# Kernel tuning notes

Hardware: AMD Instinct MI355X
Metric: run time of the kernel (lower is better)

## Reference

```python
import math
import jax
import jax.numpy as jnp
from jax import lax

D_MODEL = 2048
BATCH = 2
SEQ = 4096
DEPTH = 4

GRID_W = 64
CTX_LEN = 256
N_MIXERS = 4
NORM_EPS = 1e-6
D_FF = 4 * D_MODEL
N_ADA = 6
FNO_GROUPS = 4
GMLP_CHUNK = 128
GMLP_HEADS = 16
GMLP_WIDTH = D_MODEL
DIFF_HEADS = 8
DIFF_HEAD_DIM = D_MODEL // DIFF_HEADS // 2
DIFF_BLOCK_Q = 128
ROPE_THETA = 10000.0
GLA_HEADS = 4
GLA_DK = D_MODEL // 2
GLA_DV = D_MODEL
GLA_DK_HEAD = GLA_DK // GLA_HEADS
GLA_DV_HEAD = GLA_DV // GLA_HEADS
GLA_GATE_RANK = 16
GLA_TAU = 16.0
GLA_CHUNK = 64
GLA_IN = 2 * GLA_DK + 2 * GLA_DV + 2 * GLA_GATE_RANK


def _layer_count(kind):
    return len(range(kind, DEPTH, N_MIXERS))


def _rmsnorm(x, g, eps=NORM_EPS):
    xf = x.astype(jnp.float32)
    y = xf * lax.rsqrt(jnp.mean(xf * xf, axis=-1, keepdims=True) + eps)
    return (y * g.astype(jnp.float32)).astype(x.dtype)


def _layernorm(x, g, b, eps=1e-5):
    xf = x.astype(jnp.float32)
    mu = jnp.mean(xf, axis=-1, keepdims=True)
    xc = xf - mu
    var = jnp.mean(xc * xc, axis=-1, keepdims=True)
    return (xc * lax.rsqrt(var + eps) * g.astype(jnp.float32) + b.astype(jnp.float32)).astype(x.dtype)


def _modulate(x, g, shift, scale):
    return _rmsnorm(x, g) * (1 + scale) + shift


def _sq_relu_mlp(h, w_in, w_out):
    return jnp.square(jax.nn.relu(h @ w_in)) @ w_out


def fourier_mix(h, w_out):
    b, n, d = h.shape
    hg = h.astype(jnp.float32).reshape(b, n, FNO_GROUPS, d // FNO_GROUPS)
    f = jnp.fft.fftn(hg, axes=(1, 3), norm='ortho').real
    return f.reshape(b, n, d).astype(h.dtype) @ w_out


def chunk_gmlp(h, w_in, ln_g, ln_b, w_s, b_s, w_out):
    b, n, _ = h.shape
    z = jax.nn.gelu(h @ w_in, approximate=False)
    u, v = jnp.split(z, 2, axis=-1)
    v = _layernorm(v, ln_g, ln_b)
    vc = v.reshape(b, n // GMLP_CHUNK, GMLP_CHUNK, GMLP_HEADS, GMLP_WIDTH // GMLP_HEADS)
    s = jnp.einsum('hpq,bcqhe->bcphe', w_s, vc) + b_s.T[:, :, None]
    return (u * s.reshape(b, n, GMLP_WIDTH)) @ w_out


def _axial_rope(n, head_dim):
    rows = n // GRID_W
    row = jnp.broadcast_to(jnp.arange(rows)[:, None], (rows, GRID_W)).reshape(-1).astype(jnp.float32)
    col = jnp.broadcast_to(jnp.arange(GRID_W)[None, :], (rows, GRID_W)).reshape(-1).astype(jnp.float32)
    n_freq = head_dim // 4
    inv = ROPE_THETA ** (-jnp.arange(n_freq, dtype=jnp.float32) / n_freq)
    ang = jnp.concatenate([row[:, None] * inv, col[:, None] * inv], axis=-1)
    return jnp.cos(ang), jnp.sin(ang)


def _apply_rope(x, cos, sin):
    x1, x2 = jnp.split(x, 2, axis=-1)
    cos = cos.astype(x.dtype)
    sin = sin.astype(x.dtype)
    return jnp.concatenate([x1 * cos - x2 * sin, x1 * sin + x2 * cos], axis=-1)


def diff_attention(hx, hc, w_in, lam_vecs, subln_g, w_out, lam_init):
    b, n, d = hx.shape
    nh, hd = DIFF_HEADS, DIFF_HEAD_DIM

    def qkv(h):
        l = h.shape[1]
        q, k, v = jnp.split(h @ w_in, 3, axis=-1)
        q = q.reshape(b, l, nh, 2, hd).transpose(0, 2, 3, 1, 4)
        k = k.reshape(b, l, nh, 2, hd).transpose(0, 2, 3, 1, 4)
        v = v.reshape(b, l, nh, 2 * hd).transpose(0, 2, 1, 3)
        return q, k, v

    qx, kx, vx = qkv(hx)
    qc, kc, vc = qkv(hc)
    cos, sin = _axial_rope(n, hd)
    qx = _apply_rope(qx, cos, sin)
    kx = _apply_rope(kx, cos, sin)
    lam = (jnp.exp(jnp.sum(lam_vecs[0].astype(jnp.float32) * lam_vecs[1].astype(jnp.float32)))
           - jnp.exp(jnp.sum(lam_vecs[2].astype(jnp.float32) * lam_vecs[3].astype(jnp.float32)))
           + lam_init)
    scale = hd ** -0.5

    def attend(q, k, v):
        s = jnp.einsum('bhcqd,bhckd->bhcqk', q, k, preferred_element_type=jnp.float32) * scale
        p = jax.nn.softmax(s, axis=-1)
        a = p[:, :, 0] - lam * p[:, :, 1]
        return jnp.einsum('bhqk,bhkv->bhqv', a.astype(v.dtype), v)

    oc = attend(qc, kc, vc)
    k_all = jnp.concatenate([kx, kc], axis=3)
    v_all = jnp.concatenate([vx, vc], axis=2)
    nb = n // DIFF_BLOCK_Q
    q_blocks = jnp.moveaxis(qx.reshape(b, nh, 2, nb, DIFF_BLOCK_Q, hd), 3, 0)
    ox = lax.map(lambda qb: attend(qb, k_all, v_all), q_blocks)
    ox = jnp.moveaxis(ox, 0, 2).reshape(b, nh, n, 2 * hd)

    def finish(o):
        o = _rmsnorm(o, subln_g) * (1 - lam_init)
        return o.transpose(0, 2, 1, 3).reshape(b, o.shape[2], d) @ w_out

    return finish(ox), finish(oc)


def _gla_scan(q, k, v, g, s0):
    b, nh, l, _ = q.shape
    nc = l // GLA_CHUNK
    mask = jnp.tril(jnp.ones((GLA_CHUNK, GLA_CHUNK), dtype=bool))

    def to_chunks(t):
        return jnp.moveaxis(t.reshape(b, nh, nc, GLA_CHUNK, t.shape[-1]), 2, 0)

    def step(s, inp):
        qc, kc, vc, gc = inp
        bcum = jnp.cumsum(gc, axis=-2)
        blast = bcum[..., -1:, :]
        q_dec = qc * jnp.exp(bcum)
        k_inv = kc * jnp.exp(-bcum)
        k_tail = kc * jnp.exp(blast - bcum)
        att = jnp.where(mask, jnp.einsum('bhtd,bhsd->bhts', q_dec, k_inv), 0.0)
        o = jnp.einsum('bhtd,bhdv->bhtv', q_dec, s) + jnp.einsum('bhts,bhsv->bhtv', att, vc)
        s_new = jnp.exp(blast)[..., 0, :, None] * s + jnp.einsum('bhsd,bhsv->bhdv', k_tail, vc)
        return s_new, o

    s_final, o = lax.scan(step, s0, (to_chunks(q), to_chunks(k), to_chunks(v), to_chunks(g)))
    return jnp.moveaxis(o, 0, 2).reshape(b, nh, l, v.shape[-1]), s_final


def _gla_final_state(k, v, g):
    bcum = jnp.cumsum(g, axis=2)
    return jnp.einsum('bhsd,bhsv->bhdv', k * jnp.exp(bcum[:, :, -1:] - bcum), v)


def gla_mix(hx, hc, w_in, w_gate_up, b_gate, norm_g, w_out, need_ctx_out):
    b = hx.shape[0]
    splits = [GLA_DK, 2 * GLA_DK, 2 * GLA_DK + GLA_DV, 2 * GLA_DK + 2 * GLA_DV,
              2 * GLA_DK + 2 * GLA_DV + GLA_GATE_RANK]

    def project(h):
        l = h.shape[1]

        def heads(t, e):
            return t.reshape(b, l, GLA_HEADS, e).transpose(0, 2, 1, 3).astype(jnp.float32)

        q, k, v, r, gd_f, gd_b = jnp.split(h @ w_in, splits, axis=-1)

        def log_gate(gd, j):
            z = (gd @ w_gate_up[j] + b_gate[j]).astype(jnp.float32)
            return heads(jax.nn.log_sigmoid(z) / GLA_TAU, GLA_DK_HEAD)

        q = heads(q, GLA_DK_HEAD) * (GLA_DK_HEAD ** -0.5)
        return q, heads(k, GLA_DK_HEAD), heads(v, GLA_DV_HEAD), r, log_gate(gd_f, 0), log_gate(gd_b, 1)

    def flip(t):
        return jnp.flip(t, axis=2)

    def finish(o, r):
        o = _rmsnorm(o.astype(r.dtype), norm_g)
        l = o.shape[2]
        o = o.transpose(0, 2, 1, 3).reshape(b, l, GLA_DV)
        return (o * jax.nn.silu(r)) @ w_out

    qx, kx, vx, rx, gfx, gbx = project(hx)
    qc, kc, vc, rc, gfc, gbc = project(hc)
    zeros = jnp.zeros((b, GLA_HEADS, GLA_DK_HEAD, GLA_DV_HEAD), jnp.float32)
    if need_ctx_out:
        oc_f, sc_f = _gla_scan(qc, kc, vc, gfc, zeros)
        oc_b, sc_b = _gla_scan(flip(qc), flip(kc), flip(vc), flip(gbc), zeros)
        oc = finish(oc_f + flip(oc_b), rc)
    else:
        sc_f = _gla_final_state(kc, vc, gfc)
        sc_b = _gla_final_state(flip(kc), flip(vc), flip(gbc))
        oc = None
    ox_f, _ = _gla_scan(qx, kx, vx, gfx, sc_f)
    ox_b, _ = _gla_scan(flip(qx), flip(kx), flip(vx), flip(gbx), sc_b)
    return finish(ox_f + flip(ox_b), rx), oc


def setup_inputs(seed: int = 0) -> dict:
    key = jax.random.key(seed)
    keys = iter(jax.random.split(key, 32))
    f32 = jnp.float32
    d = D_MODEL

    def nrm(shape, scale):
        return jax.random.normal(next(keys), shape, f32) * scale

    def gain(shape):
        return 1.0 + 0.05 * jax.random.normal(next(keys), shape, f32)

    n_a, n_b, n_c, n_d = (_layer_count(m) for m in range(N_MIXERS))
    return {
        'x': nrm((BATCH, SEQ, d), 1.0),
        'c': nrm((BATCH, d), 1.0),
        'ctx': nrm((BATCH, CTX_LEN, d), 1.0),
        'c_ctx': nrm((d,), 1.0),
        'w_ada': nrm((DEPTH, d, N_ADA * d), 0.5 * d ** -0.5),
        'b_ada': nrm((DEPTH, N_ADA * d), 0.02),
        'g_norm_mix': gain((DEPTH, d)),
        'g_norm_ffn': gain((DEPTH, d)),
        'w_ffn_in': nrm((DEPTH, d, D_FF), d ** -0.5),
        'w_ffn_out': nrm((DEPTH, D_FF, d), D_FF ** -0.5),
        'g_final': gain((d,)),
        'fno_w_out': nrm((n_a, d, d), d ** -0.5),
        'gmlp_w_in': nrm((n_b, d, 2 * GMLP_WIDTH), d ** -0.5),
        'gmlp_ln_g': gain((n_b, GMLP_WIDTH)),
        'gmlp_ln_b': nrm((n_b, GMLP_WIDTH), 0.02),
        'gmlp_w_s': nrm((n_b, GMLP_HEADS, GMLP_CHUNK, GMLP_CHUNK), GMLP_CHUNK ** -0.5),
        'gmlp_b_s': gain((n_b, GMLP_HEADS, GMLP_CHUNK)),
        'gmlp_w_out': nrm((n_b, GMLP_WIDTH, d), GMLP_WIDTH ** -0.5),
        'diff_w_in': nrm((n_c, d, 3 * d), d ** -0.5),
        'diff_lambda': nrm((n_c, 4, DIFF_HEAD_DIM), 0.1),
        'diff_subln_g': gain((n_c, 2 * DIFF_HEAD_DIM)),
        'diff_w_out': nrm((n_c, d, d), d ** -0.5),
        'gla_w_in': nrm((n_d, d, GLA_IN), d ** -0.5),
        'gla_w_gate_up': nrm((n_d, 2, GLA_GATE_RANK, GLA_DK), GLA_GATE_RANK ** -0.5),
        'gla_b_gate': nrm((n_d, 2, GLA_DK), 0.1),
        'gla_norm_g': gain((n_d, GLA_DV_HEAD)),
        'gla_w_out': nrm((n_d, GLA_DV, d), GLA_DV ** -0.5),
    }


def reference(x, c, ctx, c_ctx, w_ada, b_ada, g_norm_mix, g_norm_ffn, w_ffn_in, w_ffn_out, g_final,
              fno_w_out, gmlp_w_in, gmlp_ln_g, gmlp_ln_b, gmlp_w_s, gmlp_b_s, gmlp_w_out,
              diff_w_in, diff_lambda, diff_subln_g, diff_w_out,
              gla_w_in, gla_w_gate_up, gla_b_gate, gla_norm_g, gla_w_out):
    silu_c = jax.nn.silu(c)
    silu_cc = jax.nn.silu(c_ctx)
    for i in range(DEPTH):
        kind, j = i % N_MIXERS, i // N_MIXERS
        last = i == DEPTH - 1
        mod_x = (silu_c @ w_ada[i] + b_ada[i])[:, None, :]
        mod_c = silu_cc @ w_ada[i] + b_ada[i]
        sh1, sc1, ga1, sh2, sc2, ga2 = jnp.split(mod_x, N_ADA, axis=-1)
        ch1, cs1, cg1, ch2, cs2, cg2 = jnp.split(mod_c, N_ADA, axis=-1)
        hx = _modulate(x, g_norm_mix[i], sh1, sc1)
        hc = _modulate(ctx, g_norm_mix[i], ch1, cs1)
        if kind == 0:
            ox, oc = fourier_mix(hx, fno_w_out[j]), fourier_mix(hc, fno_w_out[j])
        elif kind == 1:
            gp = (gmlp_w_in[j], gmlp_ln_g[j], gmlp_ln_b[j], gmlp_w_s[j], gmlp_b_s[j], gmlp_w_out[j])
            ox, oc = chunk_gmlp(hx, *gp), chunk_gmlp(hc, *gp)
        elif kind == 2:
            lam_init = 0.8 - 0.6 * math.exp(-0.3 * i)
            ox, oc = diff_attention(hx, hc, diff_w_in[j], diff_lambda[j], diff_subln_g[j],
                                    diff_w_out[j], lam_init)
        else:
            ox, oc = gla_mix(hx, hc, gla_w_in[j], gla_w_gate_up[j], gla_b_gate[j], gla_norm_g[j],
                             gla_w_out[j], not last)
        x = x + ga1 * ox
        x = x + ga2 * _sq_relu_mlp(_modulate(x, g_norm_ffn[i], sh2, sc2), w_ffn_in[i], w_ffn_out[i])
        if not last:
            ctx = ctx + cg1 * oc
            ctx = ctx + cg2 * _sq_relu_mlp(_modulate(ctx, g_norm_ffn[i], ch2, cs2), w_ffn_in[i], w_ffn_out[i])
    return _rmsnorm(x, g_final)
```

## Files before the change

kernel.hip:

```cpp
#include <hip/hip_runtime.h>
#include <math.h>
#include <stdio.h>
#include <stdint.h>
constexpr int D = 2048, BATCH = 2, SEQ = 4096, CTX = 256, RB = SEQ + CTX, M = BATCH * RB, DFF = 8192;
constexpr int NMOD = 6 * D;
constexpr int LDH = DFF + 64;
#define LAS __attribute__((address_space(3)))
#define GAS __attribute__((address_space(1)))
typedef unsigned short bf16_t;
typedef short bf16x8 __attribute__((ext_vector_type(8)));
typedef float f32x4 __attribute__((ext_vector_type(4)));
typedef float f32x2 __attribute__((ext_vector_type(2)));
typedef float f32x16 __attribute__((ext_vector_type(16)));
typedef unsigned u32x4 __attribute__((ext_vector_type(4)));
typedef unsigned u32x2 __attribute__((ext_vector_type(2)));
typedef short s16x4 __attribute__((ext_vector_type(4)));

__device__ __forceinline__ unsigned cvt_pk_bf16(float lo, float hi) { unsigned r; asm volatile("v_cvt_pk_bf16_f32 %0, %1, %2" : "=v"(r) : "v"(lo), "v"(hi)); return r; }
__device__ __forceinline__ float bf2f(unsigned short h) { return __uint_as_float((unsigned)h << 16); }
__device__ __forceinline__ float bflo(unsigned w) { return __uint_as_float(w << 16); }
__device__ __forceinline__ float bfhi(unsigned w) { return __uint_as_float(w & 0xffff0000u); }
#define LDS_WAIT() asm volatile("s_waitcnt lgkmcnt(0)" ::: "memory")
#define VM_WAIT() asm volatile("s_waitcnt vmcnt(0)" ::: "memory")

__device__ __forceinline__ int fresh_tid() { int t = threadIdx.x; asm volatile("" : "+v"(t)); return t; }
__device__ __forceinline__ int mrow_of_tile(int pm) { const int b = pm >= 17 ? 1 : 0; const int t = pm - 17 * b; return t == 16 ? 2 : b; }

namespace pg8 {
constexpr int BM = 256, BK = 64, HALF = 128, HTB = HALF * BK * 2, STAGE_BYTES = 8 * HTB, NXCD = 8, WGM = 8;
__host__ __device__ __forceinline__ int lds_byte(int r, int c) { const int st = (r >> 4) * 2 + (c >> 5), rr = r & 15, cc = c & 31, ob = rr * 64 + cc * 2; return st * 1024 + (ob ^ (((ob >> 9) & 1) << 5)); }
__host__ __device__ __forceinline__ void stage_rc(int b, int& R, int& C) { const int st = b / 1024, sb = b % 1024, swz = sb ^ (((sb >> 9) & 1) << 5); R = (st >> 1) * 16 + swz / 64; C = (st & 1) * 32 + (swz % 64) / 2; }
__host__ __device__ __forceinline__ int perm32(int rho) { const int n = rho >> 4, i = rho & 15; return 8 * (i >> 2) + 4 * n + (i & 3); }

struct Unit { int pm, pn, z; size_t aoff, boff; };
struct Gemm { const bf16_t* A; const bf16_t* Bt; int lda, ldb, K; };

__device__ __forceinline__ bool static_tile(int i, int G, int c, int nM, int nN, int& pm, int& pn) {
    const int nwg = nM * nN; const long L = (long)i * G + c; if (L >= nwg) return false;
    int wgid = (int)L; { const int q = nwg / NXCD, r = nwg % NXCD, xcd = wgid % NXCD, off = wgid / NXCD; wgid = (xcd < r ? xcd * (q + 1) : r * (q + 1) + (xcd - r) * q) + off; }
    const int nig = WGM * nN, gid = wgid / nig, fm = gid * WGM, gsz = (nM - fm) < WGM ? (nM - fm) : WGM;
    pm = fm + ((wgid % nig) % gsz); pn = (wgid % nig) / gsz; return true;
}
struct Sched2D {
    int nM, nN, G, c, lda, ldb, skip_ctx, rep = 1;
    __device__ __forceinline__ bool next(int i, Unit& u) const {
        int pm, pn; if (!static_tile(rep == 2 ? (i >> 1) : i, G, c, nM, nN, pm, pn)) return false;
        if (skip_ctx) pm += (pm >= 16) ? 1 : 0;
        u.pm = pm; u.pn = pn; u.z = (rep == 2) ? (i & 1) : 0; u.aoff = (size_t)pm * BM * lda * 2; u.boff = (size_t)pn * BM * ldb * 2; return true;
    }
};

template <class Epi, class Sched, bool ALIGN_EPI>
__device__ __forceinline__ void gemm_phase(LAS unsigned char* lds, const Gemm g, const Sched& S, const Epi& E) {
    const int tid = fresh_tid(), wid = __builtin_amdgcn_readfirstlane(tid >> 6), lane = tid & 63, wr = wid >> 2, wc = wid & 3, fr = lane & 15, fq = lane >> 4;
    const int nt = g.K / BK;
    unsigned voffA[2], voffB[2];
#pragma unroll
    for (int i = 0; i < 2; ++i) { int R, C; stage_rc(tid * 16 + i * 8192, R, C); const int Rb = Epi::PERM ? ((R & ~31) + perm32(R & 31)) : R;
        voffA[i] = (unsigned)(R * g.lda + C) * 2u; voffB[i] = (unsigned)(Rb * g.ldb + C) * 2u; }
    const size_t kstep = (size_t)(BK * 2);
    const size_t hstepA = (size_t)HALF * g.lda * 2, hstepB = (size_t)HALF * g.ldb * 2;
    const unsigned ldsw = (unsigned)wid * 1024u;
    const int aoff = lds_byte(wr * 64 + fr, fq * 8), boff = lds_byte(wc * 32 + fr, fq * 8);
#define PG8_SA(b, h) (((b) * 2 + (h)) * HTB)
#define PG8_SB(b, h) ((4 + (b) * 2 + (h)) * HTB)
#define PG8_STAGE(bufoff, gbase, voff) do { _Pragma("unroll") for (int _i = 0; _i < 2; ++_i) \
        __builtin_amdgcn_global_load_lds((const unsigned*)((const char*)(gbase) + (voff)[_i]), (LAS unsigned*)(lds + (bufoff) + ldsw + _i * 8192), 16, 0, 0); } while (0)
#define PG8_LDA(dst, b, h) do { _Pragma("unroll") for (int m = 0; m < 4; ++m) _Pragma("unroll") for (int k = 0; k < 2; ++k) dst[m][k] = *(const LAS bf16x8*)(lds + PG8_SA(b, h) + aoff + m * 2048 + k * 1024); } while (0)
#define PG8_LDB(dst, b, h) do { _Pragma("unroll") for (int n = 0; n < 2; ++n) _Pragma("unroll") for (int k = 0; k < 2; ++k) dst[n][k] = *(const LAS bf16x8*)(lds + PG8_SB(b, h) + boff + n * 2048 + k * 1024); } while (0)
#define PG8_MMA(ai, bj, At, Bt) do { __builtin_amdgcn_s_setprio(1); _Pragma("unroll") for (int m = 0; m < 4; ++m) _Pragma("unroll") for (int n = 0; n < 2; ++n) _Pragma("unroll") for (int k = 0; k < 2; ++k) \
        acc[ai][bj][m][n] = __builtin_amdgcn_mfma_f32_16x16x32_bf16(Bt[n][k], At[m][k], acc[ai][bj][m][n], 0, 0, 0); __builtin_amdgcn_s_setprio(0); } while (0)
#define PG8_WAIT_V(n) asm volatile("s_waitcnt vmcnt(" #n ")" ::: "memory")
#define PG8_WAIT_L(n) asm volatile("s_waitcnt lgkmcnt(" #n ")" ::: "memory")
#define PG8_BAR __builtin_amdgcn_s_barrier()
#define PG8_SCHED __builtin_amdgcn_sched_barrier(0)
    Unit cur, nxt; int ui = 0;
    if (!S.next(0, cur)) return;
    f32x4 acc[2][2][4][2];
#pragma unroll
    for (int a = 0; a < 2; ++a)
#pragma unroll
        for (int b = 0; b < 2; ++b)
#pragma unroll
            for (int m = 0; m < 4; ++m)
#pragma unroll
                for (int n = 0; n < 2; ++n) acc[a][b][m][n] = (f32x4){0.f, 0.f, 0.f, 0.f};
    bf16x8 At[4][2], B0[2][2], B1[2][2];
    const char* cA = (const char*)g.A + cur.aoff; const char* cB = (const char*)g.Bt + cur.boff;
    PG8_STAGE(PG8_SB(0, 0), cB, voffB); PG8_STAGE(PG8_SB(0, 1), cB + hstepB, voffB); PG8_STAGE(PG8_SA(0, 0), cA, voffA); PG8_STAGE(PG8_SA(0, 1), cA + hstepA, voffA);
    if (wr == 1) PG8_BAR;
    PG8_WAIT_V(2); PG8_BAR;
    PG8_STAGE(PG8_SB(1, 0), cB + kstep, voffB); PG8_STAGE(PG8_SA(1, 0), cA + kstep, voffA); PG8_STAGE(PG8_SB(1, 1), cB + hstepB + kstep, voffB);
    PG8_WAIT_V(6); PG8_BAR;
    for (;;) {
        const bool has_next = S.next(ui + 1, nxt);
        const char* nA = has_next ? (const char*)g.A + nxt.aoff : cA; const char* nB = has_next ? (const char*)g.Bt + nxt.boff : cB;
        for (int t = 0; t < nt; t += 2) {
            const bool last = (t == nt - 2);
            const char* a1 = cA + (size_t)(t + 1) * kstep;
            const char* a2 = last ? nA : cA + (size_t)(t + 2) * kstep; const char* b2 = last ? nB : cB + (size_t)(t + 2) * kstep;
            const char* a3 = a2 + kstep; const char* b3 = b2 + kstep;
            PG8_LDB(B0, 0, 0); PG8_LDB(B1, 0, 1); PG8_SCHED; PG8_LDA(At, 0, 0); PG8_STAGE(PG8_SA(1, 1), a1 + hstepA, voffA);
            PG8_WAIT_V(8); PG8_WAIT_L(0); PG8_BAR; PG8_MMA(0, 0, At, B0); PG8_MMA(0, 1, At, B1); PG8_BAR; PG8_SCHED;
            PG8_LDA(At, 0, 1); PG8_STAGE(PG8_SB(0, 0), b2, voffB); PG8_STAGE(PG8_SB(0, 1), b2 + hstepB, voffB); PG8_STAGE(PG8_SA(0, 0), a2, voffA);
            PG8_WAIT_V(8); PG8_WAIT_L(0); PG8_BAR; PG8_MMA(1, 0, At, B0); PG8_MMA(1, 1, At, B1); PG8_BAR; PG8_SCHED;
            PG8_LDB(B0, 1, 0); PG8_LDB(B1, 1, 1); PG8_SCHED; PG8_LDA(At, 1, 0); PG8_STAGE(PG8_SA(0, 1), a2 + hstepA, voffA);
            PG8_WAIT_V(8); PG8_WAIT_L(0); PG8_BAR; PG8_MMA(0, 0, At, B0); PG8_MMA(0, 1, At, B1); PG8_BAR; PG8_SCHED;
            PG8_LDA(At, 1, 1); PG8_STAGE(PG8_SB(1, 0), b3, voffB); PG8_STAGE(PG8_SB(1, 1), b3 + hstepB, voffB); PG8_STAGE(PG8_SA(1, 0), a3, voffA);
            PG8_WAIT_V(8); PG8_WAIT_L(0); PG8_BAR; PG8_MMA(1, 0, At, B0); PG8_MMA(1, 1, At, B1); PG8_BAR; PG8_SCHED;
        }
        if constexpr (ALIGN_EPI) { if (wr == 0) PG8_BAR; }
        E(acc, cur, wr, wc, fr, fq);
        if (!has_next) break;
#pragma unroll
        for (int a = 0; a < 2; ++a)
#pragma unroll
            for (int b = 0; b < 2; ++b)
#pragma unroll
                for (int m = 0; m < 4; ++m)
#pragma unroll
                    for (int n = 0; n < 2; ++n) acc[a][b][m][n] = (f32x4){0.f, 0.f, 0.f, 0.f};
        cur = nxt; cA = nA; cB = nB; ++ui;
        if constexpr (ALIGN_EPI) { if (wr == 1) PG8_BAR; }
    }
    PG8_WAIT_V(0);
    if constexpr (!ALIGN_EPI) { if (wr == 0) PG8_BAR; }
    PG8_BAR;
#undef PG8_SA
#undef PG8_SB
#undef PG8_STAGE
#undef PG8_LDA
#undef PG8_LDB
#undef PG8_MMA
#undef PG8_WAIT_V
#undef PG8_WAIT_L
#undef PG8_BAR
#undef PG8_SCHED
}

__device__ __forceinline__ f32x2 gelu_pk(f32x2 v) {
    const f32x2 av = __builtin_elementwise_abs(v), d = av * 0.2316418882f + 1.0f;
    f32x2 t; t.x = __builtin_amdgcn_rcpf(d.x); t.y = __builtin_amdgcn_rcpf(d.y);
    f32x2 q = t * 0.5307027145f + (-0.7265760135f); q = q * t + 0.7107068705f; q = q * t + (-0.142248368f); q = q * t + 0.127414796f; q = q * t;
    const f32x2 s = (v * v) * (-0.72134752044f);
    f32x2 e; e.x = __builtin_amdgcn_exp2f(s.x); e.y = __builtin_amdgcn_exp2f(s.y);
    const f32x2 m = v * (q * e), r = v - m;
    f32x2 o; o.x = v.x < 0.f ? m.x : r.x; o.y = v.y < 0.f ? m.y : r.y; return o;
}
template <int ACT> struct EpiBf16 {
    static constexpr bool PERM = true;
    bf16_t* O; int ldc; float scale;
    __device__ __forceinline__ void operator()(const f32x4 (&acc)[2][2][4][2], const Unit& u, int wr, int wc, int fr, int fq) const {
        const int row0 = u.pm * BM + wr * 64 + fr, col0 = u.pn * BM + wc * 32 + 8 * fq;
#pragma unroll
        for (int ai = 0; ai < 2; ++ai)
#pragma unroll
            for (int m = 0; m < 4; ++m) { bf16_t* rowp = O + (size_t)(row0 + ai * HALF + m * 16) * ldc + col0;
#pragma unroll
                for (int bj = 0; bj < 2; ++bj) { f32x4 v0 = acc[ai][bj][m][0], v1 = acc[ai][bj][m][1];
                    if (ACT == 2) { v0 = __builtin_elementwise_max(v0, (f32x4){0.f, 0.f, 0.f, 0.f}); v1 = __builtin_elementwise_max(v1, (f32x4){0.f, 0.f, 0.f, 0.f}); v0 = v0 * v0; v1 = v1 * v1; }
                    else { v0 = v0 * scale; v1 = v1 * scale; }
                    u32x4 w; w.x = cvt_pk_bf16(v0[0], v0[1]); w.y = cvt_pk_bf16(v0[2], v0[3]); w.z = cvt_pk_bf16(v1[0], v1[1]); w.w = cvt_pk_bf16(v1[2], v1[3]);
                    *(u32x4*)(rowp + bj * HALF) = w; } }
    }
};
struct EpiResid {
    static constexpr bool PERM = false;
    float* X; const float* gate;
    __device__ __forceinline__ void operator()(const f32x4 (&acc)[2][2][4][2], const Unit& u, int wr, int wc, int fr, int fq) const {
        const int row0 = u.pm * BM + wr * 64 + fr, col0 = u.pn * BM + wc * 32 + 4 * fq;
        const float* gp = gate + (size_t)mrow_of_tile(u.pm) * NMOD + col0; const float msk = u.z ? 0.f : 1.f;
        f32x4 gv[2][2];
#pragma unroll
        for (int bj = 0; bj < 2; ++bj)
#pragma unroll
            for (int n = 0; n < 2; ++n) gv[bj][n] = *(const f32x4*)(gp + bj * HALF + n * 16);
#pragma unroll
        for (int ai = 0; ai < 2; ++ai)
#pragma unroll
            for (int m = 0; m < 4; ++m) { float* rowp = X + (size_t)(row0 + ai * HALF + m * 16) * D + col0;
#pragma unroll
                for (int bj = 0; bj < 2; ++bj)
#pragma unroll
                    for (int n = 0; n < 2; ++n) { f32x4* p = (f32x4*)(rowp + bj * HALF + n * 16); *p = *p + gv[bj][n] * acc[ai][bj][m][n] * msk; } }
    }
};

template <bool STATS> struct EpiGeluStats {
    static constexpr bool PERM = true;
    bf16_t* O; int ldc; float* stats;
    __device__ __forceinline__ void operator()(const f32x4 (&acc)[2][2][4][2], const Unit& u, int wr, int wc, int fr, int fq) const {
        const int row0 = u.pm * BM + wr * 64 + fr, col0 = u.pn * BM + wc * 32 + 8 * fq;
        const bool st = STATS && (u.pn >= 8);
#pragma unroll
        for (int ai = 0; ai < 2; ++ai)
#pragma unroll
            for (int m = 0; m < 4; ++m) { const int row = row0 + ai * HALF + m * 16; bf16_t* rowp = O + (size_t)row * ldc + col0; float s = 0.f, q = 0.f;
#pragma unroll
                for (int bj = 0; bj < 2; ++bj) { f32x4 v0 = acc[ai][bj][m][0], v1 = acc[ai][bj][m][1];
                    f32x2 a = gelu_pk((f32x2){v0[0], v0[1]}), b = gelu_pk((f32x2){v0[2], v0[3]}), c = gelu_pk((f32x2){v1[0], v1[1]}), d = gelu_pk((f32x2){v1[2], v1[3]});
                    s += (a.x + a.y) + (b.x + b.y) + (c.x + c.y) + (d.x + d.y);
                    q += (a.x * a.x + a.y * a.y) + (b.x * b.x + b.y * b.y) + (c.x * c.x + c.y * c.y) + (d.x * d.x + d.y * d.y);
                    u32x4 w; w.x = cvt_pk_bf16(a.x, a.y); w.y = cvt_pk_bf16(b.x, b.y); w.z = cvt_pk_bf16(c.x, c.y); w.w = cvt_pk_bf16(d.x, d.y);
                    *(u32x4*)(rowp + bj * HALF) = w; }
                if (st) { s += __shfl_xor(s, 16); s += __shfl_xor(s, 32); q += __shfl_xor(q, 16); q += __shfl_xor(q, 32);
                    if (fq == 0) *(f32x2*)(stats + (((size_t)row * 8 + (u.pn - 8)) * 4 + wc) * 2) = (f32x2){s, q}; } }
    }
};
struct SchedChan {
    int G, c;
    __device__ __forceinline__ bool next(int i, Unit& u) const {
        const int L = i * G + c; if (L >= 544) return false;
        int b, g, pm, pn, ctx;
        if (L < 512) { ctx = 0; pn = L & 15; pm = (L >> 4) & 3; g = (L >> 6) & 3; b = L >> 8; }
        else { const int r = L - 512; ctx = 1; pn = 0; pm = r & 3; g = (r >> 2) & 3; b = r >> 4; }
        u.pm = pm; u.pn = pn; u.z = b | (g << 1) | (ctx << 3);
        u.aoff = (size_t)pm * BM * 512 * 2;
        u.boff = ((size_t)(b * RB + (ctx ? SEQ : pn * BM)) * D + g * 512) * 2;
        return true;
    }
};
struct EpiChan {
    static constexpr bool PERM = true;
    bf16_t* PB; bf16_t* PBc;
    __device__ __forceinline__ void operator()(const f32x4 (&acc)[2][2][4][2], const Unit& u, int wr, int wc, int fr, int fq) const {
        const int b = u.z & 1, g = (u.z >> 1) & 3, ctx = u.z >> 3;
        const int ldc = ctx ? 512 : LDH;
        bf16_t* base = (ctx ? PBc + (size_t)b * 2048 * 512 : PB + (size_t)b * 2048 * LDH) + (size_t)(g * 512 + (u.pm & 1) * 256) * ldc + (u.pm >> 1) * (ctx ? 256 : 4096) + u.pn * BM;
        const int row0 = wr * 64 + fr, col0 = wc * 32 + 8 * fq;
#pragma unroll
        for (int ai = 0; ai < 2; ++ai)
#pragma unroll
            for (int m = 0; m < 4; ++m) { bf16_t* rowp = base + (size_t)(row0 + ai * HALF + m * 16) * ldc + col0;
#pragma unroll
                for (int bj = 0; bj < 2; ++bj) { const f32x4 v0 = acc[ai][bj][m][0], v1 = acc[ai][bj][m][1];
                    u32x4 w; w.x = cvt_pk_bf16(v0[0], v0[1]); w.y = cvt_pk_bf16(v0[2], v0[3]); w.z = cvt_pk_bf16(v1[0], v1[1]); w.w = cvt_pk_bf16(v1[2], v1[3]);
                    *(u32x4*)(rowp + bj * HALF) = w; } }
    }
};
struct SchedPosL {
    int G, c, rep = 1;
    __device__ __forceinline__ bool next(int i, Unit& u) const {
        int pm, pn; if (!static_tile(rep == 2 ? (i >> 1) : i, G, c, 32, 8, pm, pn)) return false;
        const int b = pm >> 4; pm &= 15;
        u.pm = b * 17 + pm; u.pn = pn; u.z = b; u.aoff = (size_t)pm * BM * LDH * 2; u.boff = ((size_t)b * 2048 + pn * BM) * LDH * 2; return true;
    }
};
struct SchedPosC {
    int G, c;
    __device__ __forceinline__ bool next(int i, Unit& u) const {
        const int L = i * G + (G - 1 - c); if (L >= 16) return false;
        const int b = L >> 3, pn = L & 7;
        u.pm = b * 17 + 16; u.pn = pn; u.z = b; u.aoff = 0; u.boff = ((size_t)b * 2048 + pn * BM) * 512 * 2; return true;
    }
};

struct EpiQKV {
    static constexpr bool PERM = true;
    bf16_t* O; const float* rope;
    __device__ __forceinline__ void operator()(const f32x4 (&acc)[2][2][4][2], const Unit& u, int wr, int wc, int fr, int fq) const {
        const int rloc = wr * 64 + fr, col0 = u.pn * BM + wc * 32 + 8 * fq;
        const int mr = mrow_of_tile(u.pm); const bool dorope = (u.pn < 16) && (mr != 2);
        const int b = u.pm >= 17 ? 1 : 0, t0 = (u.pm - 17 * b) * BM; const int i0 = wc * 16 + 4 * fq;
        const float qs = (u.pn < 8) ? 0.12751743074602448f : 1.f;
#pragma unroll
        for (int ai = 0; ai < 2; ++ai)
#pragma unroll
            for (int m = 0; m < 4; ++m) { const int rl = rloc + ai * HALF + m * 16; bf16_t* rowp = O + (size_t)(u.pm * BM + rl) * 6144 + col0;
                f32x4 cs = {1.f, 1.f, 1.f, 1.f}, sn = {0.f, 0.f, 0.f, 0.f};
                if (dorope) { const int pos = t0 + rl; cs = *(const f32x4*)(rope + (size_t)pos * 64 + i0); sn = *(const f32x4*)(rope + (size_t)4096 * 64 + (size_t)pos * 64 + i0); }
                cs = cs * qs; sn = sn * qs;
#pragma unroll
                for (int bj = 0; bj < 2; ++bj) { const f32x4 v0 = acc[ai][bj][m][0], v1 = acc[ai][bj][m][1];
                    const float e0 = v0[0] * cs[0] - v0[1] * sn[0], o0 = v0[0] * sn[0] + v0[1] * cs[0];
                    const float e1 = v0[2] * cs[1] - v0[3] * sn[1], o1 = v0[2] * sn[1] + v0[3] * cs[1];
                    const float e2 = v1[0] * cs[2] - v1[1] * sn[2], o2 = v1[0] * sn[2] + v1[1] * cs[2];
                    const float e3 = v1[2] * cs[3] - v1[3] * sn[3], o3 = v1[2] * sn[3] + v1[3] * cs[3];
                    u32x4 w; w.x = cvt_pk_bf16(e0, o0); w.y = cvt_pk_bf16(e1, o1); w.z = cvt_pk_bf16(e2, o2); w.w = cvt_pk_bf16(e3, o3);
                    *(u32x4*)(rowp + bj * HALF) = w; } }
    }
};

struct EpiGla {
    static constexpr bool PERM = true;
    bf16_t* O; float* GD;
    __device__ __forceinline__ void operator()(const f32x4 (&acc)[2][2][4][2], const Unit& u, int wr, int wc, int fr, int fq) const {
        const int row0 = u.pm * BM + wr * 64 + fr, col0 = u.pn * BM + wc * 32 + 8 * fq;
        const bool gd = (u.pn == 24) && (wc == 0);
#pragma unroll
        for (int ai = 0; ai < 2; ++ai)
#pragma unroll
            for (int m = 0; m < 4; ++m) { const int row = row0 + ai * HALF + m * 16; bf16_t* rowp = O + (size_t)row * 6400 + col0;
#pragma unroll
                for (int bj = 0; bj < 2; ++bj) { const f32x4 v0 = acc[ai][bj][m][0], v1 = acc[ai][bj][m][1];
                    u32x4 w; w.x = cvt_pk_bf16(v0[0], v0[1]); w.y = cvt_pk_bf16(v0[2], v0[3]); w.z = cvt_pk_bf16(v1[0], v1[1]); w.w = cvt_pk_bf16(v1[2], v1[3]);
                    *(u32x4*)(rowp + bj * HALF) = w;
                    if (bj == 0 && gd) { *(f32x4*)(GD + (size_t)row * 32 + 8 * fq) = v0; *(f32x4*)(GD + (size_t)row * 32 + 8 * fq + 4) = v1; } } }
    }
};

struct SchedCtxSplit {
    int nN, KS, G, c, lda, ldb, kpiece;
    __device__ __forceinline__ bool next(int i, Unit& u) const {
        const int L = i * G + c; if (L >= 2 * nN * KS) return false;
        const int ks = L / (2 * nN), rem = L % (2 * nN), bt = rem / nN, pn = rem % nN;
        u.pm = bt ? 33 : 16; u.pn = pn; u.z = ks | (bt << 8);
        u.aoff = ((size_t)u.pm * BM * lda + (size_t)ks * kpiece) * 2; u.boff = ((size_t)pn * BM * ldb + (size_t)ks * kpiece) * 2; return true;
    }
};
struct EpiPartial {
    static constexpr bool PERM = false;
    float* PB;
    __device__ __forceinline__ void operator()(const f32x4 (&acc)[2][2][4][2], const Unit& u, int wr, int wc, int fr, int fq) const {
        const int ks = u.z & 255, bt = u.z >> 8;
        float* base = PB + ((size_t)ks * 512 + bt * 256 + wr * 64 + fr) * D + u.pn * BM + wc * 32 + 4 * fq;
#pragma unroll
        for (int ai = 0; ai < 2; ++ai)
#pragma unroll
            for (int m = 0; m < 4; ++m) { float* rowp = base + (size_t)(ai * HALF + m * 16) * D;
#pragma unroll
                for (int bj = 0; bj < 2; ++bj)
#pragma unroll
                    for (int n = 0; n < 2; ++n) *(f32x4*)(rowp + bj * HALF + n * 16) = acc[ai][bj][m][n]; }
    }
};
}

#define XB_TMO      128
#define XB_XCNT(j)  (256  + 64 * (j))
#define XB_XSUB(j)  (1280 + 64 * (j))
#define XB_XGEN(j)  (2304 + 64 * (j))
#define XB_TOP      3328
#define XB_TOPGEN   3392
#define XCD_BAR_WORDS 3456
#define XB_SPIN_CAP (1u << 18)
__device__ __forceinline__ unsigned xb_ld(unsigned* p)              { return __hip_atomic_load(p, __ATOMIC_RELAXED, __HIP_MEMORY_SCOPE_AGENT); }
__device__ __forceinline__ unsigned xb_add(unsigned* p, unsigned v) { return __hip_atomic_fetch_add(p, v, __ATOMIC_RELAXED, __HIP_MEMORY_SCOPE_AGENT); }
__device__ __forceinline__ unsigned xb_xcc_id() { return (unsigned)__builtin_amdgcn_s_getreg((3 << 11) | 20) & 0xFu; }
#define XB_SPIN(cond, bar) do { unsigned _sp = 0; while (cond) { __builtin_amdgcn_s_sleep(1); \
    if ((++_sp & 255u) == 0u) { if (xb_ld(&(bar)[XB_TMO])) break; if (_sp > XB_SPIN_CAP) { atomicAdd(&(bar)[XB_TMO], 1u); break; } } } } while (0)
struct XcdBarrier { unsigned* bar; unsigned x; volatile LAS unsigned* st; };
__device__ __forceinline__ XcdBarrier xcd_barrier_post(unsigned* bar, volatile LAS unsigned* st) {
    XcdBarrier b; b.bar = bar; b.x = xb_xcc_id(); b.st = st;
    if (threadIdx.x == 0) (void)xb_add(&bar[XB_XCNT(b.x)], 1u);
    return b;
}
__device__ __forceinline__ void xcd_barrier_complete(unsigned* bar, unsigned x, unsigned& nloc, unsigned& nx) {
    const unsigned G = gridDim.x * gridDim.y * gridDim.z;
    unsigned sum, cnt, mine, sp = 0u;
    for (;;) {
        sum = 0u; cnt = 0u; mine = 0u;
#pragma unroll
        for (unsigned j = 0; j < 16; ++j) { const unsigned c = xb_ld(&bar[XB_XCNT(j)]); sum += c; cnt += (c > 0u) ? 1u : 0u; mine = (j == x) ? c : mine; }
        if (sum == G) break;
        __builtin_amdgcn_s_sleep(1);
        if ((++sp & 255u) == 0u) { if (xb_ld(&bar[XB_TMO])) break; if (sp > XB_SPIN_CAP) { atomicAdd(&bar[XB_TMO], 1u); break; } }
    }
    nloc = mine > 0u ? mine : 1u; nx = cnt > 0u ? cnt : 1u;
}
__device__ __forceinline__ void xcd_barrier(const XcdBarrier& b) {
    asm volatile("s_waitcnt vmcnt(0)" ::: "memory");
    __syncthreads();
    if (threadIdx.x == 0) {
        unsigned* bar = b.bar;
        __builtin_amdgcn_s_waitcnt(0);
        unsigned nloc = b.st[0], nx = b.st[1];
        if (nloc == 0u) { xcd_barrier_complete(bar, b.x, nloc, nx); b.st[0] = nloc; b.st[1] = nx; }
        const unsigned old = xb_add(&bar[XB_XSUB(b.x)], 1u);
        const unsigned gen = old / nloc;
        if (old + 1u == (gen + 1u) * nloc) {
            __builtin_amdgcn_fence(__ATOMIC_RELEASE, "agent");
            asm volatile("s_waitcnt vmcnt(0)" ::: "memory");
            const unsigned og = xb_add(&bar[XB_TOP], 1u);
            const unsigned tg = og / nx;
            if (og + 1u == (tg + 1u) * nx) xb_add(&bar[XB_TOPGEN], 1u);
            else XB_SPIN(xb_ld(&bar[XB_TOPGEN]) == tg, bar);
            __builtin_amdgcn_fence(__ATOMIC_ACQUIRE, "agent");
            xb_add(&bar[XB_XGEN(b.x)], 1u);
            asm volatile("s_waitcnt vmcnt(0)" ::: "memory");
        } else {
            XB_SPIN(xb_ld(&bar[XB_XGEN(b.x)]) == gen, bar);
            __builtin_amdgcn_fence(__ATOMIC_ACQUIRE, "agent");
            asm volatile("s_waitcnt vmcnt(0)" ::: "memory");
        }
    }
    __syncthreads();
}
constexpr size_t MiB = 1u << 20;
constexpr size_t WS_CTL = 0, CTL_ZERO_BYTES = 4 * MiB;
constexpr size_t WS_MOD = 1 * MiB;
constexpr size_t WS_WIN_T = 4 * MiB;
constexpr size_t WS_WOUT_T = WS_WIN_T + 128 * MiB;
constexpr size_t WS_FNO_T = WS_WOUT_T + 130 * MiB;
constexpr size_t WS_GMIN_T = WS_FNO_T + 8 * MiB;
constexpr size_t WS_GMOUT_T = WS_GMIN_T + 16 * MiB;
constexpr size_t WS_DFIN_T = WS_GMOUT_T + 8 * MiB;
constexpr size_t WS_DFOUT_T = WS_DFIN_T + 24 * MiB;
constexpr size_t WS_GLIN_T = WS_DFOUT_T + 8 * MiB;
constexpr size_t WS_GLOUT_T = WS_GLIN_T + 25 * MiB;
constexpr size_t WS_TC = WS_GLOUT_T + 8 * MiB;
constexpr size_t WS_PT = WS_TC + 1 * MiB;
constexpr size_t WS_PC = WS_PT + 65 * MiB;
constexpr size_t WS_ROPE = WS_PC + 1 * MiB;
constexpr size_t WS_GMWS = WS_ROPE + 2 * MiB;
constexpr size_t WS_XR = WS_GMWS + 1 * MiB;
constexpr size_t WS_H = WS_XR + 68 * MiB;
constexpr size_t WS_BIG = WS_H + 34 * MiB;
constexpr size_t WS_A2 = WS_BIG + 138 * MiB;
constexpr size_t WS_F1 = WS_A2 + 34 * MiB;
constexpr size_t WS_F2 = WS_F1 + 68 * MiB;
constexpr size_t WS_LNS = WS_F1;
constexpr size_t WS_G1 = WS_F2 + 68 * MiB;
constexpr size_t WS_NAIVE = WS_G1 + 128 * MiB;
constexpr size_t WS_END_MK = WS_NAIVE;

constexpr int NWAVES = 8;
constexpr int RING_BYTES = 131072, LDS_BYTES = 163840, MISC_OFF = LDS_BYTES - 1024;

struct Args { const float* in[27]; float* out; unsigned char* ws; int ph_lo, ph_hi, li, pad; };

struct Frame {
    LAS unsigned char* lds; volatile LAS unsigned* MISC; unsigned* ctl;
    int tid, lane, wave, vcu, G;
};
__device__ __forceinline__ float wave_sum(float v) {
#pragma unroll
    for (int o = 1; o < 64; o <<= 1) v += __shfl_xor(v, o);
    return v;
}
__device__ __forceinline__ unsigned f2bf(float f) { unsigned u = __float_as_uint(f); return (u + 0x7fffu + ((u >> 16) & 1u)) >> 16; }
__device__ __forceinline__ unsigned pk2(float lo, float hi) { return f2bf(lo) | (f2bf(hi) << 16); }

template <int MAP>
__device__ __forceinline__ void transpose_item(const float* W, int K, int N, bf16_t* WT, int ldt, LAS float* scr, int item, int lane) {
    const int nblk = (N + 63) / 64, kb = item / nblk, nb = item % nblk, k0 = 64 * kb, n0 = 64 * nb;
    const int c4 = (lane & 15) * 4; const bool cok = n0 + c4 < N;
#pragma unroll 8
    for (int i = 0; i < 16; ++i) { const int kk = 4 * i + (lane >> 4); f32x4 v = {0.f, 0.f, 0.f, 0.f}; if (cok) v = *(const f32x4*)(W + (size_t)(k0 + kk) * N + n0 + c4);
        LAS float* d = scr + kk * 65 + c4; d[0] = v.x; d[1] = v.y; d[2] = v.z; d[3] = v.w; }
    LDS_WAIT(); asm volatile("" ::: "memory");
    const int c = lane & 7;
#pragma unroll
    for (int j = 0; j < 8; ++j) { const int n = (lane >> 3) + 8 * j; const LAS float* s = scr + (8 * c) * 65 + n;
        u32x4 o; o.x = pk2(s[0 * 65], s[1 * 65]); o.y = pk2(s[2 * 65], s[3 * 65]); o.z = pk2(s[4 * 65], s[5 * 65]); o.w = pk2(s[6 * 65], s[7 * 65]);
        int nn = n0 + n;
        if (nn < N) {
            if (MAP == 1) { if (nn < 4096) { const int blk = nn >> 7, w = nn & 127, sgn = w >> 6, i2 = w & 63; nn = blk * 128 + 2 * i2 + sgn; } }
            *(u32x4*)(WT + (size_t)nn * ldt + k0 + 8 * c) = o; } }
    LDS_WAIT(); asm volatile("" ::: "memory");
}
template <int MAP>
__device__ __forceinline__ void transpose_all(Frame& F, const float* W, int K, int N, bf16_t* WT, int ldt = 0) {
    const int f_tid = fresh_tid(), f_lane = f_tid & 63, f_wave = __builtin_amdgcn_readfirstlane(f_tid >> 6); (void)f_lane; (void)f_wave;
    if (ldt == 0) ldt = K;
    LAS float* scr = (LAS float*)(F.lds + f_wave * 16896);
    const int gw = F.vcu * NWAVES + f_wave, NGW = F.G * NWAVES, nitems = (K / 64) * ((N + 63) / 64);
    for (int it = gw; it < nitems; it += NGW) transpose_item<MAP>(W, K, N, WT, ldt, scr, it, f_lane);
}

template <int MAP = 0>
__device__ __forceinline__ void transpose_part(Frame& F, const float* W, int K, int N, bf16_t* WT, int ldt, int part, int nparts) {
    const int f_tid = fresh_tid(), f_lane = f_tid & 63, f_wave = __builtin_amdgcn_readfirstlane(f_tid >> 6);
    LAS float* scr = (LAS float*)(F.lds + f_wave * 16896);
    const int nitems = (K / 64) * ((N + 63) / 64);
    for (int it = part * NWAVES + f_wave; it < nitems; it += nparts * NWAVES) transpose_item<MAP>(W, K, N, WT, ldt, scr, it, f_lane);
}

__device__ __forceinline__ void phase_prologue(Frame& F, const Args& a) {
    const int f_tid = fresh_tid(), f_lane = f_tid & 63, f_wave = __builtin_amdgcn_readfirstlane(f_tid >> 6); (void)f_lane; (void)f_wave;
    unsigned char* ws = a.ws;
    const int gw = F.vcu * NWAVES + f_wave, NGW = F.G * NWAVES, lane = f_lane;
    {
        float* XR = (float*)(ws + WS_XR);
        for (int row = gw; row < M; row += NGW) {
            const int b = row >= RB ? 1 : 0, t = row - b * RB;
            const float* src = t < SEQ ? a.in[0] + (size_t)(b * SEQ + t) * D : a.in[2] + (size_t)(b * CTX + (t - SEQ)) * D;
            const f32x4* s4 = (const f32x4*)src + lane; f32x4* d4 = (f32x4*)(XR + (size_t)row * D) + lane;
#pragma unroll
            for (int j = 0; j < 8; ++j) d4[64 * j] = s4[64 * j];
        }
    }
    if (F.vcu < 192) {
        float* MOD = (float*)(ws + WS_MOD);
        const float* c = a.in[1]; const float* cc = a.in[3]; const float* wa = a.in[4]; const float* ba = a.in[5];
        const int l = F.vcu / 48, jg = F.vcu % 48, col = jg * 256 + 4 * lane, w = f_wave;
        const float* wp = wa + ((size_t)l * D + w * 256) * NMOD + col;
        f32x4 a0 = {0.f, 0.f, 0.f, 0.f}, a1 = a0, a2 = a0;
#pragma unroll 8
        for (int k = 0; k < 256; ++k) {
            const f32x4 wv = *(const f32x4*)(wp + (size_t)k * NMOD);
            const int kk = w * 256 + k;
            float c0 = c[kk], c1 = c[D + kk], c2 = cc[kk];
            c0 = c0 / (1.f + __expf(-c0)); c1 = c1 / (1.f + __expf(-c1)); c2 = c2 / (1.f + __expf(-c2));
            a0 = a0 + wv * c0; a1 = a1 + wv * c1; a2 = a2 + wv * c2;
        }
        LAS float* part = (LAS float*)F.lds;
        *(LAS f32x4*)(part + (w * 3 + 0) * 256 + 4 * lane) = a0; *(LAS f32x4*)(part + (w * 3 + 1) * 256 + 4 * lane) = a1; *(LAS f32x4*)(part + (w * 3 + 2) * 256 + 4 * lane) = a2;
        __syncthreads();
        for (int i = f_tid; i < 768; i += NWAVES * 64) { const int r = i >> 8, cj = i & 255; float sacc = ba[(size_t)l * NMOD + jg * 256 + cj];
#pragma unroll
            for (int ww = 0; ww < 8; ++ww) sacc += part[(ww * 3 + r) * 256 + cj];
            MOD[((size_t)l * 3 + r) * NMOD + jg * 256 + cj] = sacc; }
        __syncthreads();
    }
    transpose_all<0>(F, a.in[8], D, DFF, (bf16_t*)(ws + WS_WIN_T));
    transpose_all<0>(F, a.in[9], DFF, D, (bf16_t*)(ws + WS_WOUT_T), LDH);
    transpose_all<0>(F, a.in[11], D, D, (bf16_t*)(ws + WS_FNO_T));
    transpose_all<0>(F, a.in[12], D, 4096, (bf16_t*)(ws + WS_GMIN_T));
    transpose_all<1>(F, a.in[18], D, 6144, (bf16_t*)(ws + WS_DFIN_T));
    transpose_all<0>(F, a.in[21], D, D, (bf16_t*)(ws + WS_DFOUT_T));
    transpose_all<0>(F, a.in[22], D, 6176, (bf16_t*)(ws + WS_GLIN_T));
    transpose_all<0>(F, a.in[26], D, D, (bf16_t*)(ws + WS_GLOUT_T));
    {
        u32x4* z = (u32x4*)((bf16_t*)(ws + WS_GLIN_T) + (size_t)6176 * D);
        const int n16 = 224 * D * 2 / 16;
        for (int i = gw * 64 + lane; i < n16; i += NGW * 64) z[i] = (u32x4){0u, 0u, 0u, 0u};
    }
    {
        bf16_t* TC = (bf16_t*)(ws + WS_TC); bf16_t* PT = (bf16_t*)(ws + WS_PT); bf16_t* PC = (bf16_t*)(ws + WS_PC);
        const int gt = gw * 64 + lane, NT = NGW * 64;
        for (int i = gt; i < 4096 * 8192 / 8; i += NT) {
            const int k = i >> 10, j0 = (i & 1023) * 8; const bool isn = j0 >= 4096; const int n0 = j0 & 4095; unsigned w[4];
#pragma unroll
            for (int e = 0; e < 8; e += 2) { float s0, c0, s1, c1; sincospif((float)((k * (n0 + e)) & 4095) * (1.f / 2048.f), &s0, &c0); sincospif((float)((k * (n0 + e + 1)) & 4095) * (1.f / 2048.f), &s1, &c1);
                w[e >> 1] = isn ? pk2(-s0, -s1) : pk2(c0, c1); }
            *(u32x4*)(PT + (size_t)k * LDH + j0) = (u32x4){w[0], w[1], w[2], w[3]};
        }
        for (int i = gt; i < 1024 * 512 / 8; i += NT) {
            const int r = i >> 6, c0 = (i & 63) * 8; const bool isn = r >= 512; const int rr = r & 511; unsigned w[4];
#pragma unroll
            for (int e = 0; e < 8; e += 2) { float s0, cc0, s1, cc1; sincospif((float)((rr * (c0 + e)) & 511) * (1.f / 256.f), &s0, &cc0); sincospif((float)((rr * (c0 + e + 1)) & 511) * (1.f / 256.f), &s1, &cc1);
                w[e >> 1] = isn ? pk2(s0, s1) : pk2(cc0, cc1); }
            *(u32x4*)(TC + (size_t)r * 512 + c0) = (u32x4){w[0], w[1], w[2], w[3]};
        }
        for (int i = gt; i < 256 * 512 / 8; i += NT) {
            const int k = i >> 6, j0 = (i & 63) * 8; const bool isn = j0 >= 256; const int n0 = j0 & 255; unsigned w[4];
#pragma unroll
            for (int e = 0; e < 8; e += 2) { float s0, c0, s1, c1; sincospif((float)((k * (n0 + e)) & 255) * (1.f / 128.f), &s0, &c0); sincospif((float)((k * (n0 + e + 1)) & 255) * (1.f / 128.f), &s1, &c1);
                w[e >> 1] = isn ? pk2(-s0, -s1) : pk2(c0, c1); }
            *(u32x4*)(PC + (size_t)k * 512 + j0) = (u32x4){w[0], w[1], w[2], w[3]};
        }
        {
            float* rc = (float*)(ws + WS_ROPE); float* rs = rc + 4096 * 64;
            for (int i = gt; i < 4096 * 64; i += NT) { const int pos = i >> 6, j = i & 63; const float inv = powf(10000.f, -(float)(j & 31) * (1.f / 32.f));
                const float ang = (float)(j < 32 ? (pos >> 6) : (pos & 63)) * inv; float sn, cs; sincosf(ang, &sn, &cs); rc[i] = cs; rs[i] = sn; }
        }
        const float* wsf = a.in[15]; bf16_t* wsb = (bf16_t*)(ws + WS_GMWS);
        for (int i = gt; i < 16 * 128 * 128 / 8; i += NT) { const f32x4 x0 = *(const f32x4*)(wsf + (size_t)i * 8), x1 = *(const f32x4*)(wsf + (size_t)i * 8 + 4);
            *(u32x4*)(wsb + (size_t)i * 8) = (u32x4){pk2(x0.x, x0.y), pk2(x0.z, x0.w), pk2(x1.x, x1.y), pk2(x1.z, x1.w)}; }
    }
}

__device__ __forceinline__ void phase_modulate(Frame& F, float* X, const float* g, const float* shift, const float* scale, bf16_t* H, bool skip_ctx, const float* pend = nullptr, int pend_ks = 0, const float* pgate = nullptr) {
    const int f_tid = fresh_tid(), f_lane = f_tid & 63, f_wave = __builtin_amdgcn_readfirstlane(f_tid >> 6); (void)f_lane; (void)f_wave;
    const int gw = F.vcu * NWAVES + f_wave, NGW = F.G * NWAVES, lane = f_lane;
    for (int row = gw; row < M; row += NGW) {
        const int mr = mrow_of_tile(row >> 8);
        if (skip_ctx && mr == 2) continue;
        f32x4* xr = (f32x4*)(X + (size_t)row * D) + lane;
        f32x4 v[8]; float s = 0.f;
#pragma unroll
        for (int j = 0; j < 8; ++j) v[j] = xr[64 * j];
        if (pend && mr == 2) {
            const int b = row >= RB ? 1 : 0, cr = b * 256 + (row - b * RB - SEQ);
            f32x4 ps[8];
#pragma unroll
            for (int j = 0; j < 8; ++j) ps[j] = (f32x4){0.f, 0.f, 0.f, 0.f};
            for (int ks = 0; ks < pend_ks; ++ks) { const f32x4* pp = (const f32x4*)(pend + ((size_t)ks * 512 + cr) * D) + lane;
#pragma unroll
                for (int j = 0; j < 8; ++j) ps[j] = ps[j] + pp[64 * j]; }
            const f32x4* pg4 = (const f32x4*)(pgate + (size_t)2 * NMOD) + lane;
#pragma unroll
            for (int j = 0; j < 8; ++j) { v[j] = v[j] + pg4[64 * j] * ps[j]; xr[64 * j] = v[j]; }
        }
#pragma unroll
        for (int j = 0; j < 8; ++j) s += (v[j].x * v[j].x + v[j].y * v[j].y) + (v[j].z * v[j].z + v[j].w * v[j].w);
        const float r = rsqrtf(wave_sum(s) * (1.f / D) + 1e-6f);
        const f32x4* g4 = (const f32x4*)g + lane; const f32x4* sc4 = (const f32x4*)(scale + (size_t)mr * NMOD) + lane; const f32x4* sh4 = (const f32x4*)(shift + (size_t)mr * NMOD) + lane;
        u32x2* o8 = (u32x2*)(H + (size_t)row * D) + lane;
#pragma unroll
        for (int j = 0; j < 8; ++j) { const f32x4 o = v[j] * r * g4[64 * j] * (sc4[64 * j] + 1.f) + sh4[64 * j];
            u32x2 w; w.x = cvt_pk_bf16(o.x, o.y); w.y = cvt_pk_bf16(o.z, o.w); o8[64 * j] = w; }
    }
}
__device__ __forceinline__ void phase_final(Frame& F, const float* X, const float* g, float* out) {
    const int f_tid = fresh_tid(), f_lane = f_tid & 63, f_wave = __builtin_amdgcn_readfirstlane(f_tid >> 6); (void)f_lane; (void)f_wave;
    const int gw = F.vcu * NWAVES + f_wave, NGW = F.G * NWAVES, lane = f_lane;
    for (int orow = gw; orow < BATCH * SEQ; orow += NGW) {
        const int b = orow >> 12, t = orow & 4095;
        const f32x4* xr = (const f32x4*)(X + (size_t)(b * RB + t) * D) + lane;
        f32x4 v[8]; float s = 0.f;
#pragma unroll
        for (int j = 0; j < 8; ++j) { v[j] = xr[64 * j]; s += (v[j].x * v[j].x + v[j].y * v[j].y) + (v[j].z * v[j].z + v[j].w * v[j].w); }
        const float r = rsqrtf(wave_sum(s) * (1.f / D) + 1e-6f);
        const f32x4* g4 = (const f32x4*)g + lane; f32x4* o4 = (f32x4*)(out + (size_t)orow * D) + lane;
#pragma unroll
        for (int j = 0; j < 8; ++j) o4[64 * j] = v[j] * r * g4[64 * j];
    }
}

__device__ __forceinline__ void phase_spatial(Frame& F, const bf16_t* Z, const float* LNS, const float* ln_g, const float* ln_b, const bf16_t* WsB, const float* b_s, bf16_t* OUT) {
    const int f_tid = fresh_tid(), f_lane = f_tid & 63, f_wave = __builtin_amdgcn_readfirstlane(f_tid >> 6); (void)f_lane; (void)f_wave;
    LAS bf16_t* VT = (LAS bf16_t*)(F.lds); LAS float* S = (LAS float*)(F.lds + 36864); LAS float* ST = (LAS float*)(F.lds + 104448);
    const int tid = f_tid, lane = f_lane, w = f_wave, l32 = lane & 31, hi = lane >> 5;
    for (int unit = F.vcu; unit < 68 * 16; unit += F.G) {
        const int chunk = unit >> 4, h = unit & 15; const int row0 = chunk * 128;
        if (tid < 128) { float sm = 0.f, sq = 0.f; const f32x2* pp = (const f32x2*)(LNS + (size_t)(row0 + tid) * 64);
#pragma unroll
            for (int j = 0; j < 32; ++j) { const f32x2 t = pp[j]; sm += t.x; sq += t.y; }
            const float mu = sm * (1.f / 2048.f); const float var = sq * (1.f / 2048.f) - mu * mu;
            ST[tid * 2] = mu; ST[tid * 2 + 1] = rsqrtf(fmaxf(var, 0.f) + 1e-5f); }
        __syncthreads();
#pragma unroll
        for (int i = 0; i < 4; ++i) { const int idx = tid + 512 * i, q = idx >> 4, e8 = (idx & 15) * 8;
            const u32x4 raw = *(const u32x4*)(Z + (size_t)(row0 + q) * 4096 + 2048 + h * 128 + e8);
            const float mu = ST[q * 2], rs = ST[q * 2 + 1];
            const f32x4 g0 = *(const f32x4*)(ln_g + h * 128 + e8), g1 = *(const f32x4*)(ln_g + h * 128 + e8 + 4), b0 = *(const f32x4*)(ln_b + h * 128 + e8), b1 = *(const f32x4*)(ln_b + h * 128 + e8 + 4);
            float v[8] = {bflo(raw.x), bfhi(raw.x), bflo(raw.y), bfhi(raw.y), bflo(raw.z), bfhi(raw.z), bflo(raw.w), bfhi(raw.w)};
            const float gg[8] = {g0.x, g0.y, g0.z, g0.w, g1.x, g1.y, g1.z, g1.w}, bb[8] = {b0.x, b0.y, b0.z, b0.w, b1.x, b1.y, b1.z, b1.w};
#pragma unroll
            for (int j = 0; j < 8; ++j) { const float o = (v[j] - mu) * rs * gg[j] + bb[j]; VT[(e8 + j) * 136 + q] = (bf16_t)f2bf(o); } }
        __syncthreads();
        const int pt = w >> 1, et0 = (w & 1) * 2;
        f32x16 acc0 = {}, acc1 = {};
        const bf16_t* Ap = WsB + ((size_t)h * 128 + pt * 32 + l32) * 128 + hi * 8;
#pragma unroll
        for (int ks = 0; ks < 8; ++ks) {
            const bf16x8 af = *(const bf16x8*)(Ap + ks * 16);
            const bf16x8 b0 = *(const LAS bf16x8*)(VT + (et0 * 32 + l32) * 136 + ks * 16 + hi * 8);
            const bf16x8 b1 = *(const LAS bf16x8*)(VT + ((et0 + 1) * 32 + l32) * 136 + ks * 16 + hi * 8);
            acc0 = __builtin_amdgcn_mfma_f32_32x32x16_bf16(af, b0, acc0, 0, 0, 0);
            acc1 = __builtin_amdgcn_mfma_f32_32x32x16_bf16(af, b1, acc1, 0, 0, 0);
        }
#pragma unroll
        for (int r = 0; r < 16; ++r) { const int p = pt * 32 + (r & 3) + 8 * (r >> 2) + 4 * hi; const float bs = b_s[h * 128 + p];
            S[p * 132 + et0 * 32 + l32] = acc0[r] + bs; S[p * 132 + (et0 + 1) * 32 + l32] = acc1[r] + bs; }
        __syncthreads();
#pragma unroll
        for (int i = 0; i < 4; ++i) { const int idx = tid + 512 * i, p = idx >> 4, e8 = (idx & 15) * 8;
            const u32x4 raw = *(const u32x4*)(Z + (size_t)(row0 + p) * 4096 + h * 128 + e8);
            const LAS float* sp = S + p * 132 + e8;
            u32x4 o; o.x = cvt_pk_bf16(bflo(raw.x) * sp[0], bfhi(raw.x) * sp[1]); o.y = cvt_pk_bf16(bflo(raw.y) * sp[2], bfhi(raw.y) * sp[3]);
            o.z = cvt_pk_bf16(bflo(raw.z) * sp[4], bfhi(raw.z) * sp[5]); o.w = cvt_pk_bf16(bflo(raw.w) * sp[6], bfhi(raw.w) * sp[7]);
            *(u32x4*)(OUT + (size_t)(row0 + p) * D + h * 128 + e8) = o; }
        __syncthreads();
    }
}

__device__ __forceinline__ void phase_lnstats(Frame& F, const bf16_t* Z, float* LNS) {
    const int f_tid = fresh_tid(), f_lane = f_tid & 63, f_wave = __builtin_amdgcn_readfirstlane(f_tid >> 6); (void)f_lane; (void)f_wave;
    const int gw = F.vcu * NWAVES + f_wave, NGW = F.G * NWAVES, lane = f_lane;
    for (int row = gw; row < M; row += NGW) {
        const u32x4* zr = (const u32x4*)(Z + (size_t)row * 4096 + 2048) + lane; float s = 0.f, q = 0.f;
#pragma unroll
        for (int j = 0; j < 4; ++j) { const u32x4 r = zr[64 * j]; const float v[8] = {bflo(r.x), bfhi(r.x), bflo(r.y), bfhi(r.y), bflo(r.z), bfhi(r.z), bflo(r.w), bfhi(r.w)};
#pragma unroll
            for (int e = 0; e < 8; ++e) { s += v[e]; q += v[e] * v[e]; } }
        s = wave_sum(s); q = wave_sum(q);
        if (lane < 32) *(f32x2*)(LNS + (size_t)row * 64 + lane * 2) = lane == 0 ? (f32x2){s, q} : (f32x2){0.f, 0.f};
    }
}
namespace attn2 {
using bf16 = unsigned short;
constexpr float THR2 = 11.5f;
#define KSWZ(row, colB) ((row) * 256 + ((colB) ^ (((row) & 7) << 4)))
#define SBAR() __builtin_amdgcn_sched_barrier(0)
__device__ __forceinline__ int crow(int r, int hi) { return (r & 3) + 8 * (r >> 2) + 4 * hi; }
__device__ __forceinline__ unsigned cvtpk(float lo, float hi) { unsigned r; asm volatile("v_cvt_pk_bf16_f32 %0, %1, %2" : "=v"(r) : "v"(lo), "v"(hi)); return r; }
__device__ __forceinline__ int v_rd_base(int lane) { return ((lane & 3) << 3) | (((lane >> 2) & 3) << 6) | (((lane >> 4) & 1) << 5) | (((lane >> 5) & 1) << 8); }
constexpr int v_rd_off(int d0, int ks, int half) { return (d0 >> 2) * 16384 + (d0 & 3) * 512 + ks * 4096 + half * 2048; }
template <int OFF> __device__ __forceinline__ s16x4 tr_read(int vb) {
  s16x4 r; asm volatile("ds_read_b64_tr_b16 %0, %1 offset:%2" : "=&v"(r) : "v"(vb), "i"(OFF) : "memory"); return r;
}
#define TRD(D0, HF, A0, A1, A2, A3) do { A0 = tr_read<v_rd_off(D0, 2 * HF, 0)>(vb); A1 = tr_read<v_rd_off(D0, 2 * HF, 1)>(vb); A2 = tr_read<v_rd_off(D0, 2 * HF + 1, 0)>(vb); A3 = tr_read<v_rd_off(D0, 2 * HF + 1, 1)>(vb); } while (0)
#define PVM(OD, A0, A1, A2, A3) do { OD = __builtin_amdgcn_mfma_f32_32x32x16_bf16(paA, (bf16x8){A0[0], A0[1], A0[2], A0[3], A1[0], A1[1], A1[2], A1[3]}, OD, 0, 0, 0); \
    OD = __builtin_amdgcn_mfma_f32_32x32x16_bf16(paB, (bf16x8){A2[0], A2[1], A2[2], A2[3], A3[0], A3[1], A3[2], A3[3]}, OD, 0, 0, 0); } while (0)
#define LW(n) do { asm volatile("s_waitcnt lgkmcnt(" #n ")" ::: "memory"); SBAR(); } while (0)
template <int HF> __device__ __forceinline__ void pv_all(f32x16* o, int vb, bf16x8 paA, bf16x8 paB) {
  s16x4 a0, a1, a2, a3, b0, b1, b2, b3;
  TRD(0, HF, a0, a1, a2, a3); TRD(1, HF, b0, b1, b2, b3); LW(4); PVM(o[0], a0, a1, a2, a3); SBAR();
  TRD(2, HF, a0, a1, a2, a3); LW(4); PVM(o[1], b0, b1, b2, b3); SBAR();
  TRD(3, HF, b0, b1, b2, b3); LW(4); PVM(o[2], a0, a1, a2, a3); SBAR();
  TRD(4, HF, a0, a1, a2, a3); LW(4); PVM(o[3], b0, b1, b2, b3); SBAR();
  TRD(5, HF, b0, b1, b2, b3); LW(4); PVM(o[4], a0, a1, a2, a3); SBAR();
  TRD(6, HF, a0, a1, a2, a3); LW(4); PVM(o[5], b0, b1, b2, b3); SBAR();
  TRD(7, HF, b0, b1, b2, b3); LW(4); PVM(o[6], a0, a1, a2, a3); SBAR();
  LW(0); PVM(o[7], b0, b1, b2, b3); SBAR();
}
#undef TRD
#undef PVM
#undef LW
__device__ __forceinline__ void unit(const bf16* __restrict__ Qb, const bf16* __restrict__ Kb, const bf16* __restrict__ Vb, bf16* __restrict__ Ob, int seq, float lam, const float* __restrict__ gsub, LAS unsigned char* lds) {
  const int tid = fresh_tid(), wid = __builtin_amdgcn_readfirstlane(tid >> 6), lane = tid & 63, r32 = lane & 31, hi = lane >> 5, comp = wid >> 2, wq = wid & 3;
  lam = __int_as_float(__builtin_amdgcn_readfirstlane(__float_as_int(lam)));
  LAS float* wsf = (LAS float*)(lds + 131072) + wid * 64;
  float m_reg = -1e30f, l_reg = 0.f; f32x16 o[8] = {}; bf16x8 qr[8];
  { const bf16* Qw = Qb + (long)(wq * 32 + r32) * 6144 + comp * 128 + hi * 8;
#pragma unroll
    for (int d0 = 0; d0 < 8; ++d0) qr[d0] = *reinterpret_cast<const bf16x8*>(Qw + d0 * 16); }
  const int mat = wid >> 1; const bf16* sbase = (mat < 2) ? Kb + mat * 128 : Vb + (mat - 2) * 128;
  const int rstep1 = (mat < 2) ? 4 * 6144 : 0, rstepV2 = (mat < 2) ? 0 : 4 * 6144, rstepV4 = (mat < 2) ? 0 : 16 * 6144;
#define SOFF(i) (s0 + (unsigned)((i) * rstep1 + (((i) >> 1) & 1) * rstepV2 + (((i) >> 2) & 1) * rstepV4 + ((i) & 1) * dodd))
#define ISSUE(t, buf) do { const int ln_ = fresh_tid() & 63; unsigned s0; int dodd;     \
    if (mat < 2) { const int ce = ((ln_ & 15) ^ (ln_ >> 4)) * 8; s0 = (unsigned)(((wid & 1) * 32 + (ln_ >> 4)) * 6144 + ce); dodd = (ce & 32) ? -32 : 32; } \
    else { s0 = (unsigned)(((wid & 1) * 32 + ((ln_ >> 4) & 1) * 8 + ((ln_ >> 2) & 3)) * 6144 + (ln_ >> 5) * 32 + (ln_ & 3) * 8); dodd = 64; } \
    const bf16* _s = sbase + (long)(t) * 64 * 6144; _Pragma("unroll") for (int _i = 0; _i < 8; ++_i) \
    __builtin_amdgcn_global_load_lds((const unsigned*)(_s + SOFF(_i)), (LAS unsigned*)(lds + (buf) * 65536 + wid * 8192 + _i * 1024), 16, 0, 0); } while (0)
  int kbase[4];
#pragma unroll
  for (int q = 0; q < 4; ++q) kbase[q] = r32 * 256 + ((q * 32 + hi * 16) ^ ((r32 & 7) << 4));
  const int NT = seq >> 6;
  ISSUE(0, 0); asm volatile("s_waitcnt vmcnt(0)" ::: "memory"); __syncthreads();
  if (comp == 0) {
  for (int j = 0; j < NT; ++j) {
    const int buf = j & 1;
    if (j + 1 < NT) ISSUE(j + 1, buf ^ 1);
    const LAS unsigned char* Ks = lds + buf * 65536 + comp * 16384;
    const int vb = (int)(uintptr_t)(lds + buf * 65536 + 32768) + v_rd_base(lane);
#pragma unroll
    for (int hf = 0; hf < 2; ++hf) {
      f32x16 p = {};
#pragma unroll
      for (int d0 = 0; d0 < 8; ++d0) { const bf16x8 b0 = *reinterpret_cast<const LAS bf16x8*>(Ks + kbase[d0 & 3] + (d0 >> 2) * 128 + hf * 8192);
        p = __builtin_amdgcn_mfma_f32_32x32x16_bf16(b0, qr[d0], p, 0, 0, 0); }
      float pmax = p[0];
#pragma unroll
      for (int r = 1; r < 16; ++r) pmax = fmaxf(pmax, p[r]);
      { auto rr = __builtin_amdgcn_permlane32_swap(__float_as_uint(pmax), __float_as_uint(pmax), false, false); pmax = fmaxf(__uint_as_float(rr[0]), __uint_as_float(rr[1])); }
      float mn, alpha;
      if (__builtin_expect(__all(pmax - m_reg <= THR2), 1)) { mn = m_reg; alpha = 1.f; }
      else { mn = fmaxf(m_reg, pmax); alpha = __builtin_amdgcn_exp2f(m_reg - mn); m_reg = mn; }
      float ps = 0.f;
#pragma unroll
      for (int r = 0; r < 16; ++r) { p[r] = __builtin_amdgcn_exp2f(p[r] - mn); ps += p[r]; }
      { auto rr = __builtin_amdgcn_permlane32_swap(__float_as_uint(ps), __float_as_uint(ps), false, false); ps = __uint_as_float(rr[0]) + __uint_as_float(rr[1]); }
      l_reg = l_reg * alpha + ps;
      bf16x8 paA, paB;
#define PK4(P, BASE, OUT) do { unsigned a0 = cvtpk(P[BASE + 0], P[BASE + 1]), a1 = cvtpk(P[BASE + 2], P[BASE + 3]);   \
      unsigned b0_ = cvtpk(P[BASE + 4], P[BASE + 5]), b1_ = cvtpk(P[BASE + 6], P[BASE + 7]);                              \
      auto r0 = __builtin_amdgcn_permlane32_swap(a0, b0_, false, false); auto r1 = __builtin_amdgcn_permlane32_swap(a1, b1_, false, false); \
      u32x4 w_ = {r0[0], r1[0], r0[1], r1[1]}; OUT = *reinterpret_cast<bf16x8*>(&w_); } while (0)
      PK4(p, 0, paA); PK4(p, 8, paB);
#undef PK4
      if (__any(alpha < 1.f)) { if (hi == 0) wsf[r32] = alpha; asm volatile("s_waitcnt lgkmcnt(0)" ::: "memory");
#pragma unroll
        for (int d = 0; d < 8; ++d)
#pragma unroll
          for (int r = 0; r < 16; ++r) o[d][r] *= wsf[crow(r, hi)]; }
      if (hf == 0) pv_all<0>(o, vb, paA, paB); else pv_all<1>(o, vb, paA, paB);
    }
    asm volatile("s_waitcnt vmcnt(0)" ::: "memory"); __syncthreads();
  }
  } else {
  for (int j = 0; j < NT; ++j) {
    const int buf = j & 1;
    if (j + 1 < NT) ISSUE(j + 1, buf ^ 1);
    const LAS unsigned char* Ks = lds + buf * 65536 + comp * 16384;
    const int vb = (int)(uintptr_t)(lds + buf * 65536 + 32768) + v_rd_base(lane);
    {
      f32x16 p0 = {}, p1 = {};
#pragma unroll
      for (int d0 = 0; d0 < 8; ++d0) { const bf16x8 b0 = *reinterpret_cast<const LAS bf16x8*>(Ks + kbase[d0 & 3] + (d0 >> 2) * 128), b1 = *reinterpret_cast<const LAS bf16x8*>(Ks + kbase[d0 & 3] + (d0 >> 2) * 128 + 8192);
        p0 = __builtin_amdgcn_mfma_f32_32x32x16_bf16(b0, qr[d0], p0, 0, 0, 0); p1 = __builtin_amdgcn_mfma_f32_32x32x16_bf16(b1, qr[d0], p1, 0, 0, 0); }
      float pmax = p0[0];
#pragma unroll
      for (int r = 1; r < 16; ++r) pmax = fmaxf(pmax, p0[r]);
#pragma unroll
      for (int r = 0; r < 16; ++r) pmax = fmaxf(pmax, p1[r]);
      { auto rr = __builtin_amdgcn_permlane32_swap(__float_as_uint(pmax), __float_as_uint(pmax), false, false); pmax = fmaxf(__uint_as_float(rr[0]), __uint_as_float(rr[1])); }
      float mn, alpha;
      if (__builtin_expect(__all(pmax - m_reg <= THR2), 1)) { mn = m_reg; alpha = 1.f; }
      else { mn = fmaxf(m_reg, pmax); alpha = __builtin_amdgcn_exp2f(m_reg - mn); m_reg = mn; }
#define PK4(P, BASE, OUT) do { unsigned a0 = cvtpk(P[BASE + 0], P[BASE + 1]), a1 = cvtpk(P[BASE + 2], P[BASE + 3]);   \
      unsigned b0_ = cvtpk(P[BASE + 4], P[BASE + 5]), b1_ = cvtpk(P[BASE + 6], P[BASE + 7]);                              \
      auto r0 = __builtin_amdgcn_permlane32_swap(a0, b0_, false, false); auto r1 = __builtin_amdgcn_permlane32_swap(a1, b1_, false, false); \
      u32x4 w_ = {r0[0], r1[0], r0[1], r1[1]}; OUT = *reinterpret_cast<bf16x8*>(&w_); } while (0)
      float ps = 0.f; bf16x8 pa0, pa1, pa2, pa3;
#pragma unroll
      for (int r = 0; r < 16; ++r) { p0[r] = __builtin_amdgcn_exp2f(p0[r] - mn); ps += p0[r]; }
      PK4(p0, 0, pa0); PK4(p0, 8, pa1); SBAR();
#pragma unroll
      for (int r = 0; r < 16; ++r) { p1[r] = __builtin_amdgcn_exp2f(p1[r] - mn); ps += p1[r]; }
      PK4(p1, 0, pa2); PK4(p1, 8, pa3);
      { auto rr = __builtin_amdgcn_permlane32_swap(__float_as_uint(ps), __float_as_uint(ps), false, false); ps = __uint_as_float(rr[0]) + __uint_as_float(rr[1]); }
      l_reg = l_reg * alpha + ps;
#undef PK4
      if (__any(alpha < 1.f)) { if (hi == 0) wsf[r32] = alpha; asm volatile("s_waitcnt lgkmcnt(0)" ::: "memory");
#pragma unroll
        for (int d = 0; d < 8; ++d)
#pragma unroll
          for (int r = 0; r < 16; ++r) o[d][r] *= wsf[crow(r, hi)]; }
      pv_all<0>(o, vb, pa0, pa1); pv_all<1>(o, vb, pa2, pa3);
    }
    asm volatile("s_waitcnt vmcnt(0)" ::: "memory"); __syncthreads();
  }
  }
#undef ISSUE
#undef SOFF
  if (hi == 0) wsf[r32] = l_reg; asm volatile("s_waitcnt lgkmcnt(0)" ::: "memory");
  LAS float* X = (LAS float*)(lds + wq * 32768);
  if (comp == 1) {
#pragma unroll
    for (int r = 0; r < 16; ++r) { const float ri = __builtin_amdgcn_rcpf(wsf[crow(r, hi)]);
#pragma unroll
      for (int d = 0; d < 8; ++d) X[crow(r, hi) * 256 + d * 32 + r32] = o[d][r] * ri; }
  }
  __syncthreads();
  if (comp == 0) {
#pragma unroll
    for (int r = 0; r < 16; ++r) { const float ri = __builtin_amdgcn_rcpf(wsf[crow(r, hi)]);
#pragma unroll
      for (int d = 0; d < 8; ++d) { LAS float* xp = X + crow(r, hi) * 256 + d * 32 + r32; *xp = o[d][r] * ri - lam * (*xp); } }
    asm volatile("s_waitcnt lgkmcnt(0)" ::: "memory");
    const int row = lane >> 1, half = lane & 1; const LAS float* xr = X + row * 256 + half * 128; float ssq = 0.f;
#pragma unroll 8
    for (int i = 0; i < 32; ++i) { const f32x4 v = *(const LAS f32x4*)(xr + ((i + row) & 31) * 4); ssq += (v.x * v.x + v.y * v.y) + (v.z * v.z + v.w * v.w); }
    ssq += __shfl_xor(ssq, 1);
    const float sc = rsqrtf(ssq * (1.f / 256.f) + 1e-6f) * (1.f - 0.47071301834358414f);
    bf16* orow = Ob + (long)(wq * 32 + row) * 2048 + half * 128;
#pragma unroll 4
    for (int i = 0; i < 16; ++i) { const int c8 = ((i + row) & 15) * 8; const f32x4 v0 = *(const LAS f32x4*)(xr + c8), v1 = *(const LAS f32x4*)(xr + c8 + 4);
      const f32x4 g0 = *(const f32x4*)(gsub + half * 128 + c8), g1 = *(const f32x4*)(gsub + half * 128 + c8 + 4);
      *(u32x4*)(orow + c8) = (u32x4){cvtpk(v0.x * sc * g0.x, v0.y * sc * g0.y), cvtpk(v0.z * sc * g0.z, v0.w * sc * g0.w), cvtpk(v1.x * sc * g1.x, v1.y * sc * g1.y), cvtpk(v1.z * sc * g1.z, v1.w * sc * g1.w)}; }
  }
  __syncthreads();
}
#undef KSWZ
#undef SBAR
}

__device__ __forceinline__ void phase_attention2(Frame& F, const bf16_t* QKV, const float* lamv, const float* gsub, bf16_t* OUT, int rep = 1) {
    const int lane = fresh_tid() & 63;
    const float d0 = wave_sum(lamv[lane] * lamv[128 + lane] + lamv[64 + lane] * lamv[192 + lane]);
    const float d1 = wave_sum(lamv[256 + lane] * lamv[384 + lane] + lamv[320 + lane] * lamv[448 + lane]);
    const float lam = expf(d0) - expf(d1) + 0.47071301834358414f;
    for (int it = 0;; ++it) { const int L = (it / rep) * F.G + (int)blockIdx.x; if (L >= 544) break;
        int b, h, seq; long krow0, qrow0;
        if (L < 512) { const int qb = L & 31; h = (L >> 5) & 7; b = L >> 8; seq = RB; krow0 = (long)b * RB; qrow0 = krow0 + qb * 128; }
        else { const int r = L - 512; const int qb = r & 1; h = (r >> 1) & 7; b = r >> 4; seq = CTX; krow0 = (long)b * RB + SEQ; qrow0 = krow0 + qb * 128; }
        attn2::unit(QKV + qrow0 * 6144 + h * 256, QKV + krow0 * 6144 + 2048 + h * 256, QKV + krow0 * 6144 + 4096 + h * 256, OUT + qrow0 * 2048 + h * 256, seq, lam, gsub, F.lds);
    }
}
constexpr size_t G_QD = WS_G1, G_KT = WS_G1 + 34 * MiB, G_VT = WS_G1 + 68 * MiB, G_ATT = WS_G1 + 102 * MiB, G_DEC = WS_G1 + 111 * MiB, G_GD = WS_G1 + 113 * MiB;
__device__ __forceinline__ void phase_gla_pre(Frame& F, const bf16_t* P, const float* GD, const float* wup, const float* bgate, unsigned char* ws, int rep = 1) {
    const int f_tid = fresh_tid(), f_lane = f_tid & 63, f_wave = __builtin_amdgcn_readfirstlane(f_tid >> 6); (void)f_lane; (void)f_wave;
    LAS bf16_t* QDs = (LAS bf16_t*)(F.lds); LAS bf16_t* KIs = (LAS bf16_t*)(F.lds + 33792); LAS float* gds = (LAS float*)(F.lds + 67584); LAS float* tot = (LAS float*)(F.lds + 71680); LAS bf16_t* VS = (LAS bf16_t*)(F.lds + 73728);
    bf16_t* QD = (bf16_t*)(ws + G_QD); bf16_t* KT = (bf16_t*)(ws + G_KT); bf16_t* VT = (bf16_t*)(ws + G_VT); bf16_t* ATT = (bf16_t*)(ws + G_ATT); float* DEC = (float*)(ws + G_DEC);
    const int tid = f_tid, lane = f_lane, w = f_wave, d = tid & 255, th = tid >> 8;
    for (int it = 0;; ++it) { const int unit = (it / rep) * F.G + F.vcu; if (unit >= 1088) break;
        const int dir = unit & 1, h = (unit >> 1) & 3, uidx = unit >> 3; const int b = uidx >= 68 ? 1 : 0, c = uidx - 68 * b; const bool isctx = c >= 64;
        const size_t row0 = (size_t)b * RB + (size_t)c * 64;
        { const int t = tid >> 3, r2 = (tid & 7) * 2; const f32x2 gv = *(const f32x2*)(GD + (row0 + t) * 32 + dir * 16 + r2); gds[t * 16 + r2] = gv.x; gds[t * 16 + r2 + 1] = gv.y; }
#pragma unroll
        for (int i = 0; i < 4; ++i) { const int idx = tid + 512 * i, t = idx >> 5, c8 = (idx & 31) * 8; const bf16_t* src = P + (row0 + t) * 6400 + h * 256 + c8;
            *(LAS u32x4*)(QDs + t * 264 + c8) = *(const u32x4*)src; *(LAS u32x4*)(KIs + t * 264 + c8) = *(const u32x4*)(src + 1024); }
        if (dir == 0) {
#pragma unroll
            for (int i = 0; i < 8; ++i) { const int idx = tid + 512 * i, sx = idx >> 6, c8 = (idx & 63) * 8; *(LAS u32x4*)(VS + sx * 520 + c8) = *(const u32x4*)(P + (row0 + sx) * 6400 + 2048 + h * 512 + c8); }
        }
        float wu[16];
#pragma unroll
        for (int r = 0; r < 16; ++r) wu[r] = wup[(size_t)(dir * 16 + r) * 1024 + h * 256 + d];
        const float bgv = bgate[dir * 1024 + h * 256 + d];
        __syncthreads();
        if (dir == 0) {
            u32x4* dst = (u32x4*)(VT + ((size_t)uidx * 2048 + h * 512 + tid) * 64);
#pragma unroll
            for (int s8 = 0; s8 < 8; ++s8) { unsigned e[8];
#pragma unroll
                for (int j = 0; j < 8; ++j) e[j] = VS[(s8 * 8 + j) * 520 + tid];
                dst[s8] = (u32x4){e[0] | (e[1] << 16), e[2] | (e[3] << 16), e[4] | (e[5] << 16), e[6] | (e[7] << 16)}; }
        }
        float bc[32]; float run = 0.f;
#pragma unroll
        for (int i = 0; i < 32; ++i) { const int t = th * 32 + i; float z = bgv;
#pragma unroll
            for (int r = 0; r < 16; ++r) z = fmaf(gds[t * 16 + r], wu[r], z);
            bc[i] = (fminf(z, 0.f) - __logf(1.f + __expf(-fabsf(z)))) * 0.0625f; }
        if (dir == 0) {
#pragma unroll
            for (int i = 0; i < 32; ++i) { run += bc[i]; bc[i] = run; }
        } else {
#pragma unroll
            for (int i = 31; i >= 0; --i) { run += bc[i]; bc[i] = run; }
        }
        tot[th * 256 + d] = run;
        __syncthreads();
        const float t0v = tot[d], t1v = tot[256 + d]; const float blast = t0v + t1v;
        const float addv = (dir == 0) ? (th == 1 ? t0v : 0.f) : (th == 0 ? t1v : 0.f);
        unsigned ktp[16];
#pragma unroll
        for (int i = 0; i < 32; i += 2) {
            float kt2[2];
#pragma unroll
            for (int e = 0; e < 2; ++e) { const int t = th * 32 + i + e; const float bcum = bc[i + e] + addv;
                const float qv = bf2f(QDs[t * 264 + d]), kv = bf2f(KIs[t * 264 + d]);
                const float ex = __expf(bcum); const float qd = qv * 0.0625f * ex, ki = kv * __expf(-bcum); kt2[e] = kv * __expf(blast - bcum);
                QDs[t * 264 + d] = (bf16_t)f2bf(qd); KIs[t * 264 + d] = (bf16_t)f2bf(ki); }
            ktp[i >> 1] = cvt_pk_bf16(kt2[0], kt2[1]);
        }
        { u32x4* dst = (u32x4*)(KT + ((((size_t)dir * 136 + uidx) * 4 + h) * 256 + d) * 64 + th * 32);
#pragma unroll
          for (int j = 0; j < 4; ++j) dst[j] = (u32x4){ktp[4 * j], ktp[4 * j + 1], ktp[4 * j + 2], ktp[4 * j + 3]}; }
        if (th == 0) DEC[(((size_t)dir * 136 + uidx) * 4 + h) * 256 + d] = __expf(blast);
        __syncthreads();
        if (!isctx) {
#pragma unroll
            for (int i = 0; i < 4; ++i) { const int idx = tid + 512 * i, t = idx >> 5, c8 = (idx & 31) * 8;
                *(u32x4*)(QD + ((size_t)dir * M + row0 + t) * 1024 + h * 256 + c8) = *(const LAS u32x4*)(QDs + t * 264 + c8); }
        }
        if (!isctx) {
            const int fr = lane & 15, fq = lane >> 4;
#pragma unroll
            for (int tl = 0; tl < 2; ++tl) { const int tile = 2 * w + tl, ti = tile >> 2, si = tile & 3; f32x4 acc = {0.f, 0.f, 0.f, 0.f};
#pragma unroll
                for (int ks = 0; ks < 8; ++ks) { const bf16x8 af = *(const LAS bf16x8*)(QDs + (ti * 16 + fr) * 264 + ks * 32 + fq * 8), bfr = *(const LAS bf16x8*)(KIs + (si * 16 + fr) * 264 + ks * 32 + fq * 8);
                    acc = __builtin_amdgcn_mfma_f32_16x16x32_bf16(af, bfr, acc, 0, 0, 0); }
                bf16_t* ap = ATT + ((((size_t)dir * 136 + uidx) * 4 + h) * 64) * 64;
#pragma unroll
                for (int i = 0; i < 4; ++i) { const int t = ti * 16 + 4 * fq + i, s = si * 16 + fr; const bool keep = dir == 0 ? (s <= t) : (s >= t);
                    ap[t * 64 + s] = (bf16_t)f2bf(keep ? acc[i] : 0.f); } }
        }
        __syncthreads();
    }
}
__device__ __forceinline__ void phase_gla_scan(Frame& F, unsigned char* ws, float* O0, float* O1, int rep = 1) {
    const int f_tid = fresh_tid(), f_lane = f_tid & 63, f_wave = __builtin_amdgcn_readfirstlane(f_tid >> 6); (void)f_lane; (void)f_wave;
    LAS bf16_t* QDs = (LAS bf16_t*)(F.lds); LAS bf16_t* KTs = (LAS bf16_t*)(F.lds + 33792); LAS bf16_t* VTs = (LAS bf16_t*)(F.lds + 70656); LAS bf16_t* ATs = (LAS bf16_t*)(F.lds + 75264);
    LAS float* DECs = (LAS float*)(F.lds + 84480); LAS float* PART = (LAS float*)(F.lds + 85504);
    const bf16_t* QD = (const bf16_t*)(ws + G_QD); const bf16_t* KT = (const bf16_t*)(ws + G_KT); const bf16_t* VT = (const bf16_t*)(ws + G_VT); const bf16_t* ATT = (const bf16_t*)(ws + G_ATT); const float* DEC = (const float*)(ws + G_DEC);
    const int tid = f_tid, lane = f_lane, w = f_wave, l32 = lane & 31, hi = lane >> 5;
    for (int it = 0;; ++it) { const int L = (it / rep) * F.G + (int)blockIdx.x; if (L >= 256) break;
        const int slice = L & 15, combo = L >> 4, dir = combo & 1, h = (combo >> 1) & 3, b = combo >> 3;
        float* Od = dir ? O1 : O0;
        f32x16 S = {};
        u32x4 rq[4], rk[4], rv, ra, rd;
        rv = (u32x4){0u, 0u, 0u, 0u}; rd = rv;
#define GLA_LOAD(j) do { const int cc = dir == 0 ? ((j) < 4 ? 64 + (j) : (j) - 4) : 67 - (j); const int uidx = b * 68 + cc; const size_t row0 = (size_t)b * RB + (size_t)cc * 64; \
            const size_t kb = (((size_t)dir * 136 + uidx) * 4 + h); \
            _Pragma("unroll") for (int i = 0; i < 4; ++i) { const int idx = tid + 512 * i; rq[i] = *(const u32x4*)(QD + ((size_t)dir * M + row0 + (idx >> 5)) * 1024 + h * 256 + (idx & 31) * 8); \
                rk[i] = *(const u32x4*)(KT + kb * 16384 + (size_t)idx * 8); } \
            if (tid < 256) rv = *(const u32x4*)(VT + ((size_t)uidx * 2048 + h * 512 + slice * 32 + (tid >> 3)) * 64 + (tid & 7) * 8); \
            ra = *(const u32x4*)(ATT + kb * 4096 + (size_t)tid * 8); \
            if (tid < 64) rd = *(const u32x4*)(DEC + kb * 256 + tid * 4); } while (0)
        GLA_LOAD(0);
        for (int j = 0; j < 68; ++j) {
            const int cc = dir == 0 ? (j < 4 ? 64 + j : j - 4) : 67 - j; const bool isctx = cc >= 64; const size_t row0 = (size_t)b * RB + (size_t)cc * 64;
#pragma unroll
            for (int i = 0; i < 4; ++i) { const int idx = tid + 512 * i; *(LAS u32x4*)(QDs + (idx >> 5) * 264 + (idx & 31) * 8) = rq[i]; *(LAS u32x4*)(KTs + (idx >> 3) * 72 + (idx & 7) * 8) = rk[i]; }
            if (tid < 256) *(LAS u32x4*)(VTs + (tid >> 3) * 72 + (tid & 7) * 8) = rv;
            *(LAS u32x4*)(ATs + (tid >> 3) * 72 + (tid & 7) * 8) = ra;
            if (tid < 64) *(LAS u32x4*)(DECs + tid * 4) = rd;
            __syncthreads();
            if (j + 1 < 68) GLA_LOAD(j + 1);
            bf16x8 vb[4];
#pragma unroll
            for (int ks = 0; ks < 4; ++ks) vb[ks] = *(const LAS bf16x8*)(VTs + l32 * 72 + ks * 16 + hi * 8);
            if (!isctx) {
                bf16x8 sb[2];
#pragma unroll
                for (int jj = 0; jj < 2; ++jj) { u32x4 t4 = {cvt_pk_bf16(S[8 * jj + 0], S[8 * jj + 1]), cvt_pk_bf16(S[8 * jj + 2], S[8 * jj + 3]), cvt_pk_bf16(S[8 * jj + 4], S[8 * jj + 5]), cvt_pk_bf16(S[8 * jj + 6], S[8 * jj + 7])};
                    sb[jj] = *reinterpret_cast<bf16x8*>(&t4); }
                f32x16 ao[2] = {};
#pragma unroll
                for (int tt = 0; tt < 2; ++tt)
#pragma unroll
                    for (int jj = 0; jj < 2; ++jj) { const LAS bf16_t* qp = QDs + (tt * 32 + l32) * 264 + 32 * w + 16 * jj + 4 * hi;
                        const u32x2 lo = *(const LAS u32x2*)qp, hi2 = *(const LAS u32x2*)(qp + 8); u32x4 a4 = {lo.x, lo.y, hi2.x, hi2.y};
                        ao[tt] = __builtin_amdgcn_mfma_f32_32x32x16_bf16(*reinterpret_cast<bf16x8*>(&a4), sb[jj], ao[tt], 0, 0, 0); }
                if (w < 2) {
#pragma unroll
                    for (int ks = 0; ks < 4; ++ks) { const bf16x8 af = *(const LAS bf16x8*)(ATs + (w * 32 + l32) * 72 + ks * 16 + hi * 8);
                        if (w == 0) ao[0] = __builtin_amdgcn_mfma_f32_32x32x16_bf16(af, vb[ks], ao[0], 0, 0, 0); else ao[1] = __builtin_amdgcn_mfma_f32_32x32x16_bf16(af, vb[ks], ao[1], 0, 0, 0); }
                }
#pragma unroll
                for (int tt = 0; tt < 2; ++tt)
#pragma unroll
                    for (int r = 0; r < 16; ++r) PART[(w * 64 + tt * 32 + (r & 3) + 8 * (r >> 2) + 4 * hi) * 32 + l32] = ao[tt][r];
            }
#pragma unroll
            for (int r = 0; r < 16; ++r) S[r] *= DECs[32 * w + (r & 3) + 8 * (r >> 2) + 4 * hi];
#pragma unroll
            for (int ks = 0; ks < 4; ++ks) { const bf16x8 af = *(const LAS bf16x8*)(KTs + (32 * w + l32) * 72 + ks * 16 + hi * 8);
                S = __builtin_amdgcn_mfma_f32_32x32x16_bf16(af, vb[ks], S, 0, 0, 0); }
            __syncthreads();
            if (!isctx) { const int t = tid >> 3, v4 = (tid & 7) * 4; f32x4 acc = *(const LAS f32x4*)(PART + t * 32 + v4);
#pragma unroll
                for (int ww = 1; ww < 8; ++ww) acc = acc + *(const LAS f32x4*)(PART + (ww * 64 + t) * 32 + v4);
                *(f32x4*)(Od + (row0 + t) * D + h * 512 + slice * 32 + v4) = acc; }
        }
#undef GLA_LOAD
        __syncthreads();
    }
}
__device__ __forceinline__ void phase_gla_finish(Frame& F, const float* O0, const float* O1, const bf16_t* P, const float* g, bf16_t* OUT) {
    const int f_tid = fresh_tid(), f_lane = f_tid & 63, f_wave = __builtin_amdgcn_readfirstlane(f_tid >> 6); (void)f_lane; (void)f_wave;
    const int gw = F.vcu * NWAVES + f_wave, NGW = F.G * NWAVES, lane = f_lane;
    const f32x4 ga = *(const f32x4*)(g + 8 * lane), gb = *(const f32x4*)(g + 8 * lane + 4);
    for (int lr = gw; lr < BATCH * SEQ; lr += NGW) {
        const size_t row = (size_t)(lr >> 12) * RB + (lr & 4095);
#pragma unroll
        for (int h = 0; h < 4; ++h) {
            const size_t o = row * D + h * 512 + 8 * lane;
            const f32x4 a0 = *(const f32x4*)(O0 + o) + *(const f32x4*)(O1 + o), a1 = *(const f32x4*)(O0 + o + 4) + *(const f32x4*)(O1 + o + 4);
            const float ss = wave_sum((a0.x * a0.x + a0.y * a0.y) + (a0.z * a0.z + a0.w * a0.w) + (a1.x * a1.x + a1.y * a1.y) + (a1.z * a1.z + a1.w * a1.w));
            const float rn = rsqrtf(ss * (1.f / 512.f) + 1e-6f);
            const u32x4 rr = *(const u32x4*)(P + row * 6400 + 4096 + h * 512 + 8 * lane);
            const float rv[8] = {bflo(rr.x), bfhi(rr.x), bflo(rr.y), bfhi(rr.y), bflo(rr.z), bfhi(rr.z), bflo(rr.w), bfhi(rr.w)};
            float y[8] = {a0.x * ga.x, a0.y * ga.y, a0.z * ga.z, a0.w * ga.w, a1.x * gb.x, a1.y * gb.y, a1.z * gb.z, a1.w * gb.w};
#pragma unroll
            for (int e = 0; e < 8; ++e) y[e] = y[e] * rn * (rv[e] / (1.f + __expf(-rv[e])));
            *(u32x4*)(OUT + o) = (u32x4){cvt_pk_bf16(y[0], y[1]), cvt_pk_bf16(y[2], y[3]), cvt_pk_bf16(y[4], y[5]), cvt_pk_bf16(y[6], y[7])};
        }
    }
}
enum { PH_PRO = 0, L0_MOD = 1, L0_CH = 2, L0_POS = 3, L0_OUT = 4, L0_FMOD = 5, L0_FIN = 6, L0_FOUT = 7,
       L1_MOD = 8, L1_IN = 9, L1_SP = 10, L1_OUT = 11, L1_FMOD = 12, L1_FIN = 13, L1_FOUT = 14,
       L2_MOD = 15, L2_QKV = 16, L2_ATT = 17, L2_CMB = 18, L2_OUT = 19, L2_FMOD = 20, L2_FIN = 21, L2_FOUT = 22,
       L3_MOD = 23, L3_IN = 24, L3_G1 = 25, L3_G2 = 26, L3_FSH = 27, L3_OUT = 28, L3_FMOD = 29, L3_FIN = 30, L3_FOUT = 31, PH_FINAL = 32, NPH = 33 };

__global__ void __launch_bounds__(NWAVES * 64, 2) mk_fwd(Args args) {
    extern __shared__ __attribute__((aligned(16))) unsigned char lds_raw[];
    Frame F;
    F.lds = (LAS unsigned char*)lds_raw; F.MISC = (volatile LAS unsigned*)(F.lds + MISC_OFF);
    F.tid = threadIdx.x; F.lane = F.tid & 63; F.wave = __builtin_amdgcn_readfirstlane(F.tid >> 6);
    F.G = gridDim.x; { const int bx = blockIdx.x; F.vcu = (F.G % 8 == 0) ? (bx % 8) * (F.G / 8) + bx / 8 : bx; }
    unsigned char* ws = args.ws; F.ctl = (unsigned*)(ws + WS_CTL);
    for (int u = F.tid; u < (LDS_BYTES - MISC_OFF) / 4; u += NWAVES * 64) ((LAS unsigned*)(F.lds + MISC_OFF))[u] = 0u;
    __syncthreads();
    const int lo = args.ph_lo, hi = args.ph_hi;
    XcdBarrier bar; bar.bar = F.ctl + args.li * XCD_BAR_WORDS; bar.x = 0; bar.st = F.MISC + 8;
    if (hi - lo > 1) bar = xcd_barrier_post(F.ctl + args.li * XCD_BAR_WORDS, F.MISC + 8);
#define IN(k) (lo <= (k) && (k) < hi)
#ifndef REP_BAR
#define REP_BAR 1
#endif
#define SEAM(k) do { if (IN(k) && IN((k) + 1)) { xcd_barrier(bar); if (REP_BAR == 2) xcd_barrier(bar); } } while (0)
#ifndef REP_FOUT
#define REP_FOUT 1
#endif
#ifndef REP_OUT
#define REP_OUT 1
#endif
#ifndef REP_POS
#define REP_POS 1
#endif
#ifndef REP_FIN
#define REP_FIN 1
#endif
#ifndef REP_MIXIN
#define REP_MIXIN 1
#endif
#ifndef REP_ATT
#define REP_ATT 1
#endif
#ifndef REP_G1
#define REP_G1 1
#endif
#ifndef REP_G2
#define REP_G2 1
#endif
#ifndef REP_PRO
#define REP_PRO 1
#endif
#ifndef REP_THIN
#define REP_THIN 1
#endif
    float* XR = (float*)(ws + WS_XR); const float* MOD = (const float*)(ws + WS_MOD);
    bf16_t* H = (bf16_t*)(ws + WS_H); bf16_t* BIG = (bf16_t*)(ws + WS_BIG);
    const int cu = (int)blockIdx.x;

    if (IN(PH_PRO)) { phase_prologue(F, args); if (REP_PRO == 2) { VM_WAIT(); __syncthreads(); phase_prologue(F, args); } SEAM(PH_PRO); }

#define BG_WIN(l, part, nparts)  transpose_part(F, args.in[8] + (size_t)(l) * D * DFF, D, DFF, (bf16_t*)(ws + WS_WIN_T) + (size_t)(l) * DFF * D, D, part, nparts)
#define BG_WOUT(l, part, nparts) transpose_part(F, args.in[9] + (size_t)(l) * DFF * D, DFF, D, (bf16_t*)(ws + WS_WOUT_T) + (size_t)(l) * LDH * D, LDH, part, nparts)
#define KS_OUT 8
#define KS_FOUT 16
    float* PEND = (float*)(ws + WS_F1);
#define RESID_GEMM(Aptr, Btptr, KK, LD, GATE, KS, SKIPC) do { \
        { pg8::Gemm g{Aptr, Btptr, LD, LD, KK}; pg8::Sched2D S{32, D / 256, F.G, cu, LD, LD, 1, ((KK) == DFF) ? REP_FOUT : REP_OUT}; pg8::EpiResid E{XR, GATE}; pg8::gemm_phase<pg8::EpiResid, pg8::Sched2D, true>(F.lds, g, S, E); } \
        if (!(SKIPC)) { pg8::Gemm g{Aptr, Btptr, LD, LD, (KK) / (KS)}; pg8::SchedCtxSplit S{D / 256, KS, F.G, (F.G - 1 - cu), LD, LD, (KK) / (KS)}; pg8::EpiPartial E{PEND}; pg8::gemm_phase<pg8::EpiPartial, pg8::SchedCtxSplit, true>(F.lds, g, S, E); } } while (0)
#define FFN_PHASES(l, P_FMOD, P_FIN, P_FOUT, SKIPC) \
    if (IN(P_FMOD)) { const float* mod = MOD + (size_t)(l) * 3 * NMOD; phase_modulate(F, XR, args.in[7] + (l) * D, mod + 3 * D, mod + 4 * D, H, SKIPC, (SKIPC) ? nullptr : PEND, KS_OUT, mod + 2 * D); if (REP_THIN == 2) { VM_WAIT(); __syncthreads(); phase_modulate(F, XR, args.in[7] + (l) * D, mod + 3 * D, mod + 4 * D, H, SKIPC); } SEAM(P_FMOD); } \
    if (IN(P_FIN)) { pg8::Gemm g{H, (const bf16_t*)(ws + WS_WIN_T) + (size_t)(l) * DFF * D, D, D, D}; pg8::Sched2D S{(SKIPC) ? 32 : 34, DFF / 256, F.G, cu, D, D, SKIPC, REP_FIN}; \
        pg8::EpiBf16<2> E{BIG, LDH, 1.f}; pg8::gemm_phase<pg8::EpiBf16<2>, pg8::Sched2D, true>(F.lds, g, S, E); \
        if (!(SKIPC)) { const int part_ = F.G == 256 ? cu - 64 : cu, np_ = F.G == 256 ? 192 : F.G; if (part_ >= 0) { BG_WIN((l) + 1, part_, np_); \
            } } SEAM(P_FIN); } \
    if (IN(P_FOUT)) { const float* mod = MOD + (size_t)(l) * 3 * NMOD; RESID_GEMM(BIG, (const bf16_t*)(ws + WS_WOUT_T) + (size_t)(l) * LDH * D, DFF, LDH, mod + 5 * D, KS_FOUT, SKIPC); SEAM(P_FOUT); }

    bf16_t* A2 = (bf16_t*)(ws + WS_A2);
    if (IN(L0_MOD)) { phase_modulate(F, XR, args.in[6] + 0 * D, MOD + 0 * D, MOD + 1 * D, H, false); SEAM(L0_MOD); }
    if (IN(L0_CH)) { pg8::Gemm g{(const bf16_t*)(ws + WS_TC), H, 512, D, 512}; pg8::SchedChan S{F.G, cu}; pg8::EpiChan E{BIG, BIG + (size_t)2 * 2048 * LDH};
        pg8::gemm_phase<pg8::EpiChan, pg8::SchedChan, true>(F.lds, g, S, E);
        if (F.G == 256 && cu >= 32) transpose_part(F, args.in[17], D, D, (bf16_t*)(ws + WS_GMOUT_T), D, cu - 32, 224); else if (F.G != 256) transpose_part(F, args.in[17], D, D, (bf16_t*)(ws + WS_GMOUT_T), D, cu, F.G); SEAM(L0_CH); }
    if (IN(L0_POS)) {
        { pg8::Gemm g{(const bf16_t*)(ws + WS_PT), BIG, LDH, LDH, 8192}; pg8::SchedPosL S{F.G, cu, REP_POS}; pg8::EpiBf16<0> E{A2, D, 0.00069053396600248786f};
          pg8::gemm_phase<pg8::EpiBf16<0>, pg8::SchedPosL, true>(F.lds, g, S, E); }
        { pg8::Gemm g{(const bf16_t*)(ws + WS_PC), BIG + (size_t)2 * 2048 * LDH, 512, 512, 512}; pg8::SchedPosC S{F.G, cu}; pg8::EpiBf16<0> E{A2, D, 0.0027621358640099515f};
          pg8::gemm_phase<pg8::EpiBf16<0>, pg8::SchedPosC, true>(F.lds, g, S, E); }
        SEAM(L0_POS); }
    if (IN(L0_OUT)) { RESID_GEMM(A2, (const bf16_t*)(ws + WS_FNO_T), D, D, MOD + 2 * D, KS_OUT, 0); SEAM(L0_OUT); }
    FFN_PHASES(0, L0_FMOD, L0_FIN, L0_FOUT, 0)

    if (IN(L1_MOD)) { const float* mod = MOD + (size_t)1 * 3 * NMOD; phase_modulate(F, XR, args.in[6] + 1 * D, mod + 0 * D, mod + 1 * D, H, false, PEND, KS_FOUT, MOD + (size_t)0 * 3 * NMOD + 5 * D); SEAM(L1_MOD); }
    if (IN(L1_IN)) { pg8::Gemm g{H, (const bf16_t*)(ws + WS_GMIN_T), D, D, D}; pg8::Sched2D S{34, 16, F.G, cu, D, D, 0, REP_MIXIN}; pg8::EpiGeluStats<true> E{BIG, 4096, (float*)(ws + WS_LNS)};
        pg8::gemm_phase<pg8::EpiGeluStats<true>, pg8::Sched2D, true>(F.lds, g, S, E);
        { const int part_ = F.G == 256 ? cu - 32 : cu, np_ = F.G == 256 ? 224 : F.G; if (part_ >= 0) { BG_WOUT(1, part_, np_); } } SEAM(L1_IN); }
    if (IN(L1_SP)) { phase_spatial(F, BIG, (const float*)(ws + WS_LNS), args.in[13], args.in[14], (const bf16_t*)(ws + WS_GMWS), args.in[16], A2); if (REP_THIN == 2) phase_spatial(F, BIG, (const float*)(ws + WS_LNS), args.in[13], args.in[14], (const bf16_t*)(ws + WS_GMWS), args.in[16], A2); SEAM(L1_SP); }
    if (IN(L1_OUT)) { const float* mod = MOD + (size_t)1 * 3 * NMOD; RESID_GEMM(A2, (const bf16_t*)(ws + WS_GMOUT_T), D, D, mod + 2 * D, KS_OUT, 0); SEAM(L1_OUT); }
    FFN_PHASES(1, L1_FMOD, L1_FIN, L1_FOUT, 0)

    float* F1 = (float*)(ws + WS_F1); float* F2 = (float*)(ws + WS_F2);
    if (IN(L2_MOD)) { const float* mod = MOD + (size_t)2 * 3 * NMOD; phase_modulate(F, XR, args.in[6] + 2 * D, mod + 0 * D, mod + 1 * D, H, false, PEND, KS_FOUT, MOD + (size_t)1 * 3 * NMOD + 5 * D); SEAM(L2_MOD); }
    if (IN(L2_QKV)) { pg8::Gemm g{H, (const bf16_t*)(ws + WS_DFIN_T), D, D, D}; pg8::Sched2D S{34, 24, F.G, cu, D, D, 0, REP_MIXIN}; pg8::EpiQKV E{BIG, (const float*)(ws + WS_ROPE)};
        pg8::gemm_phase<pg8::EpiQKV, pg8::Sched2D, true>(F.lds, g, S, E);
        { const int part_ = F.G == 256 ? cu - 48 : cu, np_ = F.G == 256 ? 208 : F.G; if (part_ >= 0) { BG_WOUT(2, part_, np_); } } SEAM(L2_QKV); }
    if (IN(L2_ATT)) { phase_attention2(F, BIG, args.in[19], args.in[20], A2, REP_ATT); SEAM(L2_ATT); }
    if (IN(L2_OUT)) { const float* mod = MOD + (size_t)2 * 3 * NMOD; RESID_GEMM(A2, (const bf16_t*)(ws + WS_DFOUT_T), D, D, mod + 2 * D, KS_OUT, 0); SEAM(L2_OUT); }
    FFN_PHASES(2, L2_FMOD, L2_FIN, L2_FOUT, 0)

    if (IN(L3_MOD)) { const float* mod = MOD + (size_t)3 * 3 * NMOD; phase_modulate(F, XR, args.in[6] + 3 * D, mod + 0 * D, mod + 1 * D, H, false, PEND, KS_FOUT, MOD + (size_t)2 * 3 * NMOD + 5 * D); SEAM(L3_MOD); }
    if (IN(L3_IN)) { pg8::Gemm g{H, (const bf16_t*)(ws + WS_GLIN_T), D, D, D}; pg8::Sched2D S{34, 25, F.G, cu, D, D, 0, REP_MIXIN}; pg8::EpiGla E{BIG, (float*)(ws + G_GD)};
        pg8::gemm_phase<pg8::EpiGla, pg8::Sched2D, true>(F.lds, g, S, E);
        if (F.G == 256 && cu >= 82) BG_WOUT(3, cu - 82, 174); else if (F.G != 256) BG_WOUT(3, cu, F.G); SEAM(L3_IN); }
    if (IN(L3_G1)) { phase_gla_pre(F, BIG, (const float*)(ws + G_GD), args.in[23], args.in[24], ws, REP_G1); SEAM(L3_G1); }
    if (IN(L3_G2)) { phase_gla_scan(F, ws, F1, F2, REP_G2); SEAM(L3_G2); }
    if (IN(L3_FSH)) { phase_gla_finish(F, F1, F2, BIG, args.in[25], A2); if (REP_THIN == 2) phase_gla_finish(F, F1, F2, BIG, args.in[25], A2); SEAM(L3_FSH); }
    if (IN(L3_OUT)) { const float* mod = MOD + (size_t)3 * 3 * NMOD; pg8::Gemm g{A2, (const bf16_t*)(ws + WS_GLOUT_T), D, D, D}; pg8::Sched2D S{32, D / 256, F.G, cu, D, D, 1}; pg8::EpiResid E{XR, mod + 2 * D};
        pg8::gemm_phase<pg8::EpiResid, pg8::Sched2D, true>(F.lds, g, S, E); SEAM(L3_OUT); }
    FFN_PHASES(3, L3_FMOD, L3_FIN, L3_FOUT, 1)

    if (IN(PH_FINAL)) { phase_final(F, XR, args.in[10], args.out); }
#undef IN
#undef SEAM
}
#ifndef MK_ONE_LAUNCH
#define MK_ONE_LAUNCH 1
#endif
extern "C" void kernel_launch(void* const* d_in, const int* in_sizes, int n_in, void* d_out, int out_size, void* d_ws, size_t ws_size, hipStream_t st) {
    static int grid = 0;
    if (grid == 0) {
        int dev = 0, cus = 0;
        if (hipGetDevice(&dev) != hipSuccess || hipDeviceGetAttribute(&cus, hipDeviceAttributeMultiprocessorCount, dev) != hipSuccess) { fprintf(stderr, "device query failed\n"); grid = -1; return; }
        if (hipFuncSetAttribute((const void*)mk_fwd, hipFuncAttributeMaxDynamicSharedMemorySize, LDS_BYTES) != hipSuccess) { fprintf(stderr, "hipFuncSetAttribute failed\n"); grid = -1; return; }
        if (WS_END_MK > ws_size) { fprintf(stderr, "ws too small: need %zu have %zu\n", (size_t)WS_END_MK, ws_size); grid = -1; return; }
        grid = cus;
    }
    if (grid < 0) return;
    unsigned char* wsb = (unsigned char*)d_ws;
    (void)hipMemsetAsync(wsb + WS_CTL, 0, CTL_ZERO_BYTES, st);
    Args a{};
    for (int i = 0; i < 27; ++i) a.in[i] = (const float*)d_in[i];
    a.out = (float*)d_out; a.ws = wsb;
    if (MK_ONE_LAUNCH) { a.ph_lo = 0; a.ph_hi = NPH; a.li = 0; hipLaunchKernelGGL(mk_fwd, dim3(grid), dim3(NWAVES * 64), LDS_BYTES, st, a); }
    else for (int p = 0; p < NPH; ++p) { a.ph_lo = p; a.ph_hi = p + 1; a.li = p; hipLaunchKernelGGL(mk_fwd, dim3(grid), dim3(NWAVES * 64), LDS_BYTES, st, a); }
}
```

Measured before the change: 4.815 ms.

## Exploit DFT symmetry in Fourier mix, pipeline attention over four buffers

The sequence-axis DFT GEMM now uses separate cos and sin bases of half length. It writes fp32 partials and combines them with the conjugate symmetry of a real input to produce both output rows k and N-k, which roughly halves the DFT GEMM work. The cost is an extra grid barrier and a combine pass. The differential-attention inner loop is rewritten to use 32-row KV tiles with a four-stage LDS ring. It computes QK for the next tile ahead, which replaces the double-buffer and two-branch structure. The adaLN projection is also factored into a helper, and the GLA unit indexing is reordered.

```diff
diff --git a/kernel.hip b/kernel.hip
--- a/kernel.hip
+++ b/kernel.hip
@@ -4,6 +4,7 @@
 #include <stdint.h>
 constexpr int D = 2048, BATCH = 2, SEQ = 4096, CTX = 256, RB = SEQ + CTX, M = BATCH * RB, DFF = 8192;
 constexpr int NMOD = 6 * D;
+constexpr int LDP = 4096 + 64;
 constexpr int LDH = DFF + 64;
 #define LAS __attribute__((address_space(3)))
 #define GAS __attribute__((address_space(1)))
@@ -318,6 +319,30 @@
         for (int ai = 0; ai < 2; ++ai)
 #pragma unroll
             for (int m = 0; m < 4; ++m) { float* rowp = base + (size_t)(ai * HALF + m * 16) * D;
+#pragma unroll
+                for (int bj = 0; bj < 2; ++bj)
+#pragma unroll
+                    for (int n = 0; n < 2; ++n) *(f32x4*)(rowp + bj * HALF + n * 16) = acc[ai][bj][m][n]; }
+    }
+};
+
+struct SchedPos2 {
+    int G, c, rep = 1;
+    __device__ __forceinline__ bool next(int i, Unit& u) const {
+        int pm, pn; if (!static_tile(rep == 2 ? (i >> 1) : i, G, c, 32, 8, pm, pn)) return false;
+        const int type = pm >> 4, b = (pm >> 3) & 1, p8 = pm & 7;
+        u.pm = pm; u.pn = pn; u.z = 0; u.aoff = ((size_t)(type * 2048 + p8 * BM) * LDP) * 2; u.boff = (((size_t)b * 2048 + pn * BM) * LDH + (size_t)type * 4096) * 2; return true;
+    }
+};
+struct EpiF32 {
+    static constexpr bool PERM = false;
+    float* C; int ldc;
+    __device__ __forceinline__ void operator()(const f32x4 (&acc)[2][2][4][2], const Unit& u, int wr, int wc, int fr, int fq) const {
+        float* base = C + (size_t)(u.pm * BM + wr * 64 + fr) * ldc + u.pn * BM + wc * 32 + 4 * fq;
+#pragma unroll
+        for (int ai = 0; ai < 2; ++ai)
+#pragma unroll
+            for (int m = 0; m < 4; ++m) { float* rowp = base + (size_t)(ai * HALF + m * 16) * ldc;
 #pragma unroll
                 for (int bj = 0; bj < 2; ++bj)
 #pragma unroll
@@ -466,6 +491,32 @@
     for (int it = part * NWAVES + f_wave; it < nitems; it += nparts * NWAVES) transpose_item<MAP>(W, K, N, WT, ldt, scr, it, f_lane);
 }
 
+__device__ __forceinline__ void ada_item(Frame& F, const Args& a, int l, int jg) {
+    const int f_tid = fresh_tid(), lane = f_tid & 63, w = __builtin_amdgcn_readfirstlane(f_tid >> 6);
+    float* MOD = (float*)(a.ws + WS_MOD);
+    const float* c = a.in[1]; const float* cc = a.in[3]; const float* wa = a.in[4]; const float* ba = a.in[5];
+    const int col = jg * 256 + 4 * lane;
+    const float* wp = wa + ((size_t)l * D + w * 256) * NMOD + col;
+    f32x4 a0 = {0.f, 0.f, 0.f, 0.f}, a1 = a0, a2 = a0;
+#pragma unroll 8
+    for (int k = 0; k < 256; ++k) {
+        const f32x4 wv = *(const f32x4*)(wp + (size_t)k * NMOD);
+        const int kk = w * 256 + k;
+        float c0 = c[kk], c1 = c[D + kk], c2 = cc[kk];
+        c0 = c0 / (1.f + __expf(-c0)); c1 = c1 / (1.f + __expf(-c1)); c2 = c2 / (1.f + __expf(-c2));
+        a0 = a0 + wv * c0; a1 = a1 + wv * c1; a2 = a2 + wv * c2;
+    }
+    LAS float* part = (LAS float*)F.lds;
+    __syncthreads();
+    *(LAS f32x4*)(part + (w * 3 + 0) * 256 + 4 * lane) = a0; *(LAS f32x4*)(part + (w * 3 + 1) * 256 + 4 * lane) = a1; *(LAS f32x4*)(part + (w * 3 + 2) * 256 + 4 * lane) = a2;
+    __syncthreads();
+    for (int i = f_tid; i < 768; i += NWAVES * 64) { const int r = i >> 8, cj = i & 255; float sacc = ba[(size_t)l * NMOD + jg * 256 + cj];
+#pragma unroll
+        for (int ww = 0; ww < 8; ++ww) sacc += part[(ww * 3 + r) * 256 + cj];
+        MOD[((size_t)l * 3 + r) * NMOD + jg * 256 + cj] = sacc; }
+    __syncthreads();
+}
+
 __device__ __forceinline__ void phase_prologue(Frame& F, const Args& a) {
     const int f_tid = fresh_tid(), f_lane = f_tid & 63, f_wave = __builtin_amdgcn_readfirstlane(f_tid >> 6); (void)f_lane; (void)f_wave;
     unsigned char* ws = a.ws;
@@ -480,29 +531,7 @@
             for (int j = 0; j < 8; ++j) d4[64 * j] = s4[64 * j];
         }
     }
-    if (F.vcu < 192) {
-        float* MOD = (float*)(ws + WS_MOD);
-        const float* c = a.in[1]; const float* cc = a.in[3]; const float* wa = a.in[4]; const float* ba = a.in[5];
-        const int l = F.vcu / 48, jg = F.vcu % 48, col = jg * 256 + 4 * lane, w = f_wave;
-        const float* wp = wa + ((size_t)l * D + w * 256) * NMOD + col;
-        f32x4 a0 = {0.f, 0.f, 0.f, 0.f}, a1 = a0, a2 = a0;
-#pragma unroll 8
-        for (int k = 0; k < 256; ++k) {
-            const f32x4 wv = *(const f32x4*)(wp + (size_t)k * NMOD);
-            const int kk = w * 256 + k;
-            float c0 = c[kk], c1 = c[D + kk], c2 = cc[kk];
-            c0 = c0 / (1.f + __expf(-c0)); c1 = c1 / (1.f + __expf(-c1)); c2 = c2 / (1.f + __expf(-c2));
-            a0 = a0 + wv * c0; a1 = a1 + wv * c1; a2 = a2 + wv * c2;
-        }
-        LAS float* part = (LAS float*)F.lds;
-        *(LAS f32x4*)(part + (w * 3 + 0) * 256 + 4 * lane) = a0; *(LAS f32x4*)(part + (w * 3 + 1) * 256 + 4 * lane) = a1; *(LAS f32x4*)(part + (w * 3 + 2) * 256 + 4 * lane) = a2;
-        __syncthreads();
-        for (int i = f_tid; i < 768; i += NWAVES * 64) { const int r = i >> 8, cj = i & 255; float sacc = ba[(size_t)l * NMOD + jg * 256 + cj];
-#pragma unroll
-            for (int ww = 0; ww < 8; ++ww) sacc += part[(ww * 3 + r) * 256 + cj];
-            MOD[((size_t)l * 3 + r) * NMOD + jg * 256 + cj] = sacc; }
-        __syncthreads();
-    }
+    if (F.vcu < 192) ada_item(F, a, F.vcu / 48, F.vcu % 48);
     transpose_all<0>(F, a.in[8], D, DFF, (bf16_t*)(ws + WS_WIN_T));
     transpose_all<0>(F, a.in[9], DFF, D, (bf16_t*)(ws + WS_WOUT_T), LDH);
     transpose_all<0>(F, a.in[11], D, D, (bf16_t*)(ws + WS_FNO_T));
@@ -519,12 +548,12 @@
     {
         bf16_t* TC = (bf16_t*)(ws + WS_TC); bf16_t* PT = (bf16_t*)(ws + WS_PT); bf16_t* PC = (bf16_t*)(ws + WS_PC);
         const int gt = gw * 64 + lane, NT = NGW * 64;
-        for (int i = gt; i < 4096 * 8192 / 8; i += NT) {
-            const int k = i >> 10, j0 = (i & 1023) * 8; const bool isn = j0 >= 4096; const int n0 = j0 & 4095; unsigned w[4];
+        for (int i = gt; i < 2 * 2048 * 4096 / 8; i += NT) {
+            const int row = i >> 9, n0 = (i & 511) * 8, type = row >> 11, k = row & 2047; unsigned w[4];
 #pragma unroll
             for (int e = 0; e < 8; e += 2) { float s0, c0, s1, c1; sincospif((float)((k * (n0 + e)) & 4095) * (1.f / 2048.f), &s0, &c0); sincospif((float)((k * (n0 + e + 1)) & 4095) * (1.f / 2048.f), &s1, &c1);
-                w[e >> 1] = isn ? pk2(-s0, -s1) : pk2(c0, c1); }
-            *(u32x4*)(PT + (size_t)k * LDH + j0) = (u32x4){w[0], w[1], w[2], w[3]};
+                w[e >> 1] = type ? pk2(s0, s1) : pk2(c0, c1); }
+            *(u32x4*)(PT + (size_t)row * LDP + n0) = (u32x4){w[0], w[1], w[2], w[3]};
         }
         for (int i = gt; i < 1024 * 512 / 8; i += NT) {
             const int r = i >> 6, c0 = (i & 63) * 8; const bool isn = r >= 512; const int rr = r & 511; unsigned w[4];
@@ -660,31 +689,48 @@
         if (lane < 32) *(f32x2*)(LNS + (size_t)row * 64 + lane * 2) = lane == 0 ? (f32x2){s, q} : (f32x2){0.f, 0.f};
     }
 }
-namespace attn2 {
+
+__device__ __forceinline__ void phase_fourier_combine(Frame& F, const float* Gp, const bf16_t* PosB, bf16_t* OUT) {
+    const int f_tid = fresh_tid(), f_lane = f_tid & 63, f_wave = __builtin_amdgcn_readfirstlane(f_tid >> 6);
+    const int gw = F.vcu * NWAVES + f_wave, NGW = F.G * NWAVES, lane = f_lane; constexpr float SC = 0.00069053396600248786f;
+    for (int it = gw; it < 2 * 2048; it += NGW) { const int b = it >> 11, k = it & 2047;
+        const f32x4* fc = (const f32x4*)(Gp + ((size_t)(0 * 2 + b) * 2048 + k) * D) + lane; const f32x4* fs = (const f32x4*)(Gp + ((size_t)(1 * 2 + b) * 2048 + k) * D) + lane;
+        u32x2* o1 = (u32x2*)(OUT + ((size_t)b * RB + k) * D) + lane; u32x2* o2 = (u32x2*)(OUT + ((size_t)b * RB + ((4096 - k) & 4095)) * D) + lane;
+#pragma unroll
+        for (int j = 0; j < 8; ++j) { const f32x4 c = fc[64 * j], s = fs[64 * j]; const f32x4 lo = (c - s) * SC, hi = (c + s) * SC;
+            u32x2 w; w.x = cvt_pk_bf16(lo.x, lo.y); w.y = cvt_pk_bf16(lo.z, lo.w); o1[64 * j] = w;
+            if (k != 0) { w.x = cvt_pk_bf16(hi.x, hi.y); w.y = cvt_pk_bf16(hi.z, hi.w); o2[64 * j] = w; } } }
+    for (int it = gw; it < 2 * 2048; it += NGW) { const int b = it >> 11, ch = it & 2047;
+        const u32x4* yr = (const u32x4*)(PosB + ((size_t)b * 2048 + ch) * LDH) + lane; float s = 0.f;
+#pragma unroll
+        for (int j = 0; j < 8; ++j) { const u32x4 r = yr[64 * j]; s += (bflo(r.x) - bfhi(r.x)) + (bflo(r.y) - bfhi(r.y)) + (bflo(r.z) - bfhi(r.z)) + (bflo(r.w) - bfhi(r.w)); }
+        s = wave_sum(s);
+        if (lane == 0) OUT[((size_t)b * RB + 2048) * D + ch] = (bf16_t)f2bf(s * SC); }
+}
+namespace attn3 {
 using bf16 = unsigned short;
 constexpr float THR2 = 11.5f;
-#define KSWZ(row, colB) ((row) * 256 + ((colB) ^ (((row) & 7) << 4)))
 #define SBAR() __builtin_amdgcn_sched_barrier(0)
 __device__ __forceinline__ int crow(int r, int hi) { return (r & 3) + 8 * (r >> 2) + 4 * hi; }
 __device__ __forceinline__ unsigned cvtpk(float lo, float hi) { unsigned r; asm volatile("v_cvt_pk_bf16_f32 %0, %1, %2" : "=v"(r) : "v"(lo), "v"(hi)); return r; }
 __device__ __forceinline__ int v_rd_base(int lane) { return ((lane & 3) << 3) | (((lane >> 2) & 3) << 6) | (((lane >> 4) & 1) << 5) | (((lane >> 5) & 1) << 8); }
-constexpr int v_rd_off(int d0, int ks, int half) { return (d0 >> 2) * 16384 + (d0 & 3) * 512 + ks * 4096 + half * 2048; }
+constexpr int v_rd_off(int d0, int ks, int half) { return (d0 >> 2) * 8192 + (d0 & 3) * 512 + ks * 4096 + half * 2048; }
 template <int OFF> __device__ __forceinline__ s16x4 tr_read(int vb) {
   s16x4 r; asm volatile("ds_read_b64_tr_b16 %0, %1 offset:%2" : "=&v"(r) : "v"(vb), "i"(OFF) : "memory"); return r;
 }
-#define TRD(D0, HF, A0, A1, A2, A3) do { A0 = tr_read<v_rd_off(D0, 2 * HF, 0)>(vb); A1 = tr_read<v_rd_off(D0, 2 * HF, 1)>(vb); A2 = tr_read<v_rd_off(D0, 2 * HF + 1, 0)>(vb); A3 = tr_read<v_rd_off(D0, 2 * HF + 1, 1)>(vb); } while (0)
+#define TRD(D0, A0, A1, A2, A3) do { A0 = tr_read<v_rd_off(D0, 0, 0)>(vb); A1 = tr_read<v_rd_off(D0, 0, 1)>(vb); A2 = tr_read<v_rd_off(D0, 1, 0)>(vb); A3 = tr_read<v_rd_off(D0, 1, 1)>(vb); } while (0)
 #define PVM(OD, A0, A1, A2, A3) do { OD = __builtin_amdgcn_mfma_f32_32x32x16_bf16(paA, (bf16x8){A0[0], A0[1], A0[2], A0[3], A1[0], A1[1], A1[2], A1[3]}, OD, 0, 0, 0); \
     OD = __builtin_amdgcn_mfma_f32_32x32x16_bf16(paB, (bf16x8){A2[0], A2[1], A2[2], A2[3], A3[0], A3[1], A3[2], A3[3]}, OD, 0, 0, 0); } while (0)
 #define LW(n) do { asm volatile("s_waitcnt lgkmcnt(" #n ")" ::: "memory"); SBAR(); } while (0)
-template <int HF> __device__ __forceinline__ void pv_all(f32x16* o, int vb, bf16x8 paA, bf16x8 paB) {
+__device__ __forceinline__ void pv_all(f32x16* o, int vb, bf16x8 paA, bf16x8 paB) {
   s16x4 a0, a1, a2, a3, b0, b1, b2, b3;
-  TRD(0, HF, a0, a1, a2, a3); TRD(1, HF, b0, b1, b2, b3); LW(4); PVM(o[0], a0, a1, a2, a3); SBAR();
-  TRD(2, HF, a0, a1, a2, a3); LW(4); PVM(o[1], b0, b1, b2, b3); SBAR();
-  TRD(3, HF, b0, b1, b2, b3); LW(4); PVM(o[2], a0, a1, a2, a3); SBAR();
-  TRD(4, HF, a0, a1, a2, a3); LW(4); PVM(o[3], b0, b1, b2, b3); SBAR();
-  TRD(5, HF, b0, b1, b2, b3); LW(4); PVM(o[4], a0, a1, a2, a3); SBAR();
-  TRD(6, HF, a0, a1, a2, a3); LW(4); PVM(o[5], b0, b1, b2, b3); SBAR();
-  TRD(7, HF, b0, b1, b2, b3); LW(4); PVM(o[6], a0, a1, a2, a3); SBAR();
+  TRD(0, a0, a1, a2, a3); TRD(1, b0, b1, b2, b3); LW(4); PVM(o[0], a0, a1, a2, a3); SBAR();
+  TRD(2, a0, a1, a2, a3); LW(4); PVM(o[1], b0, b1, b2, b3); SBAR();
+  TRD(3, b0, b1, b2, b3); LW(4); PVM(o[2], a0, a1, a2, a3); SBAR();
+  TRD(4, a0, a1, a2, a3); LW(4); PVM(o[3], b0, b1, b2, b3); SBAR();
+  TRD(5, b0, b1, b2, b3); LW(4); PVM(o[4], a0, a1, a2, a3); SBAR();
+  TRD(6, a0, a1, a2, a3); LW(4); PVM(o[5], b0, b1, b2, b3); SBAR();
+  TRD(7, b0, b1, b2, b3); LW(4); PVM(o[6], a0, a1, a2, a3); SBAR();
   LW(0); PVM(o[7], b0, b1, b2, b3); SBAR();
 }
 #undef TRD
@@ -698,105 +744,57 @@
   { const bf16* Qw = Qb + (long)(wq * 32 + r32) * 6144 + comp * 128 + hi * 8;
 #pragma unroll
     for (int d0 = 0; d0 < 8; ++d0) qr[d0] = *reinterpret_cast<const bf16x8*>(Qw + d0 * 16); }
-  const int mat = wid >> 1; const bf16* sbase = (mat < 2) ? Kb + mat * 128 : Vb + (mat - 2) * 128;
-  const int rstep1 = (mat < 2) ? 4 * 6144 : 0, rstepV2 = (mat < 2) ? 0 : 4 * 6144, rstepV4 = (mat < 2) ? 0 : 16 * 6144;
-#define SOFF(i) (s0 + (unsigned)((i) * rstep1 + (((i) >> 1) & 1) * rstepV2 + (((i) >> 2) & 1) * rstepV4 + ((i) & 1) * dodd))
-#define ISSUE(t, buf) do { const int ln_ = fresh_tid() & 63; unsigned s0; int dodd;     \
-    if (mat < 2) { const int ce = ((ln_ & 15) ^ (ln_ >> 4)) * 8; s0 = (unsigned)(((wid & 1) * 32 + (ln_ >> 4)) * 6144 + ce); dodd = (ce & 32) ? -32 : 32; } \
-    else { s0 = (unsigned)(((wid & 1) * 32 + ((ln_ >> 4) & 1) * 8 + ((ln_ >> 2) & 3)) * 6144 + (ln_ >> 5) * 32 + (ln_ & 3) * 8); dodd = 64; } \
-    const bf16* _s = sbase + (long)(t) * 64 * 6144; _Pragma("unroll") for (int _i = 0; _i < 8; ++_i) \
-    __builtin_amdgcn_global_load_lds((const unsigned*)(_s + SOFF(_i)), (LAS unsigned*)(lds + (buf) * 65536 + wid * 8192 + _i * 1024), 16, 0, 0); } while (0)
+  const bf16* sbase = (wid < 4) ? Kb + (wid >> 1) * 128 : Vb + ((wid - 4) >> 1) * 128;
+#define ISSUE(t, buf) do { const int ln_ = fresh_tid() & 63; const bf16* _s = sbase + (long)(t) * 32 * 6144; _Pragma("unroll") for (int _i = 0; _i < 4; ++_i) { \
+      const int g_ = (wid & 1) * 256 + _i * 64 + ln_; int row_, col_; \
+      if (wid < 4) { row_ = g_ >> 4; col_ = ((g_ & 15) ^ (row_ & 7)) * 8; } \
+      else { const int sub_ = g_ >> 5, wv_ = g_ & 31, kk_ = ((sub_ >> 2) << 3) | (wv_ >> 2); row_ = (kk_ & ~0xC) | ((kk_ & 4) << 1) | ((kk_ & 8) >> 1); col_ = ((sub_ & 3) << 5) | ((wv_ & 3) << 3); } \
+      __builtin_amdgcn_global_load_lds((const unsigned*)(_s + row_ * 6144 + col_), (LAS unsigned*)(lds + (buf) * 32768 + wid * 4096 + _i * 1024), 16, 0, 0); } } while (0)
   int kbase[4];
 #pragma unroll
   for (int q = 0; q < 4; ++q) kbase[q] = r32 * 256 + ((q * 32 + hi * 16) ^ ((r32 & 7) << 4));
-  const int NT = seq >> 6;
-  ISSUE(0, 0); asm volatile("s_waitcnt vmcnt(0)" ::: "memory"); __syncthreads();
-  if (comp == 0) {
+#define QK(P, buf) do { const LAS unsigned char* Ks_ = lds + (buf) * 32768 + comp * 8192; P = (f32x16){}; _Pragma("unroll") for (int d0 = 0; d0 < 8; ++d0) { \
+      const bf16x8 b0_ = *reinterpret_cast<const LAS bf16x8*>(Ks_ + kbase[d0 & 3] + (d0 >> 2) * 128); P = __builtin_amdgcn_mfma_f32_32x32x16_bf16(b0_, qr[d0], P, 0, 0, 0); } } while (0)
+  const int NT = seq >> 5;
+  ISSUE(0, 0); ISSUE(1, 1); ISSUE(2, 2);
+  asm volatile("s_waitcnt vmcnt(0)" ::: "memory"); __builtin_amdgcn_s_barrier(); asm volatile("" ::: "memory");
+  f32x16 pc; QK(pc, 0);
   for (int j = 0; j < NT; ++j) {
-    const int buf = j & 1;
-    if (j + 1 < NT) ISSUE(j + 1, buf ^ 1);
-    const LAS unsigned char* Ks = lds + buf * 65536 + comp * 16384;
-    const int vb = (int)(uintptr_t)(lds + buf * 65536 + 32768) + v_rd_base(lane);
-#pragma unroll
-    for (int hf = 0; hf < 2; ++hf) {
-      f32x16 p = {};
-#pragma unroll
-      for (int d0 = 0; d0 < 8; ++d0) { const bf16x8 b0 = *reinterpret_cast<const LAS bf16x8*>(Ks + kbase[d0 & 3] + (d0 >> 2) * 128 + hf * 8192);
-        p = __builtin_amdgcn_mfma_f32_32x32x16_bf16(b0, qr[d0], p, 0, 0, 0); }
-      float pmax = p[0];
-#pragma unroll
-      for (int r = 1; r < 16; ++r) pmax = fmaxf(pmax, p[r]);
-      { auto rr = __builtin_amdgcn_permlane32_swap(__float_as_uint(pmax), __float_as_uint(pmax), false, false); pmax = fmaxf(__uint_as_float(rr[0]), __uint_as_float(rr[1])); }
-      float mn, alpha;
-      if (__builtin_expect(__all(pmax - m_reg <= THR2), 1)) { mn = m_reg; alpha = 1.f; }
-      else { mn = fmaxf(m_reg, pmax); alpha = __builtin_amdgcn_exp2f(m_reg - mn); m_reg = mn; }
-      float ps = 0.f;
-#pragma unroll
-      for (int r = 0; r < 16; ++r) { p[r] = __builtin_amdgcn_exp2f(p[r] - mn); ps += p[r]; }
-      { auto rr = __builtin_amdgcn_permlane32_swap(__float_as_uint(ps), __float_as_uint(ps), false, false); ps = __uint_as_float(rr[0]) + __uint_as_float(rr[1]); }
-      l_reg = l_reg * alpha + ps;
-      bf16x8 paA, paB;
+    if (j + 3 < NT) ISSUE(j + 3, (j + 3) & 3);
+    f32x16 pn = {};
+    if (j + 1 < NT) QK(pn, (j + 1) & 3);
+    float pmax = pc[0];
+#pragma unroll
+    for (int r = 1; r < 16; ++r) pmax = fmaxf(pmax, pc[r]);
+    { auto rr = __builtin_amdgcn_permlane32_swap(__float_as_uint(pmax), __float_as_uint(pmax), false, false); pmax = fmaxf(__uint_as_float(rr[0]), __uint_as_float(rr[1])); }
+    float mn, alpha;
+    if (__builtin_expect(__all(pmax - m_reg <= THR2), 1)) { mn = m_reg; alpha = 1.f; }
+    else { mn = fmaxf(m_reg, pmax); alpha = __builtin_amdgcn_exp2f(m_reg - mn); m_reg = mn; }
+    float ps = 0.f;
+#pragma unroll
+    for (int r = 0; r < 16; ++r) { pc[r] = __builtin_amdgcn_exp2f(pc[r] - mn); ps += pc[r]; }
+    { auto rr = __builtin_amdgcn_permlane32_swap(__float_as_uint(ps), __float_as_uint(ps), false, false); ps = __uint_as_float(rr[0]) + __uint_as_float(rr[1]); }
+    l_reg = l_reg * alpha + ps;
+    bf16x8 paA, paB;
 #define PK4(P, BASE, OUT) do { unsigned a0 = cvtpk(P[BASE + 0], P[BASE + 1]), a1 = cvtpk(P[BASE + 2], P[BASE + 3]);   \
-      unsigned b0_ = cvtpk(P[BASE + 4], P[BASE + 5]), b1_ = cvtpk(P[BASE + 6], P[BASE + 7]);                              \
-      auto r0 = __builtin_amdgcn_permlane32_swap(a0, b0_, false, false); auto r1 = __builtin_amdgcn_permlane32_swap(a1, b1_, false, false); \
-      u32x4 w_ = {r0[0], r1[0], r0[1], r1[1]}; OUT = *reinterpret_cast<bf16x8*>(&w_); } while (0)
-      PK4(p, 0, paA); PK4(p, 8, paB);
+    unsigned b0_ = cvtpk(P[BASE + 4], P[BASE + 5]), b1_ = cvtpk(P[BASE + 6], P[BASE + 7]);                              \
+    auto r0 = __builtin_amdgcn_permlane32_swap(a0, b0_, false, false); auto r1 = __builtin_amdgcn_permlane32_swap(a1, b1_, false, false); \
+    u32x4 w_ = {r0[0], r1[0], r0[1], r1[1]}; OUT = *reinterpret_cast<bf16x8*>(&w_); } while (0)
+    PK4(pc, 0, paA); PK4(pc, 8, paB);
 #undef PK4
-      if (__any(alpha < 1.f)) { if (hi == 0) wsf[r32] = alpha; asm volatile("s_waitcnt lgkmcnt(0)" ::: "memory");
-#pragma unroll
-        for (int d = 0; d < 8; ++d)
-#pragma unroll
-          for (int r = 0; r < 16; ++r) o[d][r] *= wsf[crow(r, hi)]; }
-      if (hf == 0) pv_all<0>(o, vb, paA, paB); else pv_all<1>(o, vb, paA, paB);
-    }
-    asm volatile("s_waitcnt vmcnt(0)" ::: "memory"); __syncthreads();
-  }
-  } else {
-  for (int j = 0; j < NT; ++j) {
-    const int buf = j & 1;
-    if (j + 1 < NT) ISSUE(j + 1, buf ^ 1);
-    const LAS unsigned char* Ks = lds + buf * 65536 + comp * 16384;
-    const int vb = (int)(uintptr_t)(lds + buf * 65536 + 32768) + v_rd_base(lane);
-    {
-      f32x16 p0 = {}, p1 = {};
-#pragma unroll
-      for (int d0 = 0; d0 < 8; ++d0) { const bf16x8 b0 = *reinterpret_cast<const LAS bf16x8*>(Ks + kbase[d0 & 3] + (d0 >> 2) * 128), b1 = *reinterpret_cast<const LAS bf16x8*>(Ks + kbase[d0 & 3] + (d0 >> 2) * 128 + 8192);
-        p0 = __builtin_amdgcn_mfma_f32_32x32x16_bf16(b0, qr[d0], p0, 0, 0, 0); p1 = __builtin_amdgcn_mfma_f32_32x32x16_bf16(b1, qr[d0], p1, 0, 0, 0); }
-      float pmax = p0[0];
-#pragma unroll
-      for (int r = 1; r < 16; ++r) pmax = fmaxf(pmax, p0[r]);
-#pragma unroll
-      for (int r = 0; r < 16; ++r) pmax = fmaxf(pmax, p1[r]);
-      { auto rr = __builtin_amdgcn_permlane32_swap(__float_as_uint(pmax), __float_as_uint(pmax), false, false); pmax = fmaxf(__uint_as_float(rr[0]), __uint_as_float(rr[1])); }
-      float mn, alpha;
-      if (__builtin_expect(__all(pmax - m_reg <= THR2), 1)) { mn = m_reg; alpha = 1.f; }
-      else { mn = fmaxf(m_reg, pmax); alpha = __builtin_amdgcn_exp2f(m_reg - mn); m_reg = mn; }
-#define PK4(P, BASE, OUT) do { unsigned a0 = cvtpk(P[BASE + 0], P[BASE + 1]), a1 = cvtpk(P[BASE + 2], P[BASE + 3]);   \
-      unsigned b0_ = cvtpk(P[BASE + 4], P[BASE + 5]), b1_ = cvtpk(P[BASE + 6], P[BASE + 7]);                              \
-      auto r0 = __builtin_amdgcn_permlane32_swap(a0, b0_, false, false); auto r1 = __builtin_amdgcn_permlane32_swap(a1, b1_, false, false); \
-      u32x4 w_ = {r0[0], r1[0], r0[1], r1[1]}; OUT = *reinterpret_cast<bf16x8*>(&w_); } while (0)
-      float ps = 0.f; bf16x8 pa0, pa1, pa2, pa3;
-#pragma unroll
-      for (int r = 0; r < 16; ++r) { p0[r] = __builtin_amdgcn_exp2f(p0[r] - mn); ps += p0[r]; }
-      PK4(p0, 0, pa0); PK4(p0, 8, pa1); SBAR();
-#pragma unroll
-      for (int r = 0; r < 16; ++r) { p1[r] = __builtin_amdgcn_exp2f(p1[r] - mn); ps += p1[r]; }
-      PK4(p1, 0, pa2); PK4(p1, 8, pa3);
-      { auto rr = __builtin_amdgcn_permlane32_swap(__float_as_uint(ps), __float_as_uint(ps), false, false); ps = __uint_as_float(rr[0]) + __uint_as_float(rr[1]); }
-      l_reg = l_reg * alpha + ps;
-#undef PK4
-      if (__any(alpha < 1.f)) { if (hi == 0) wsf[r32] = alpha; asm volatile("s_waitcnt lgkmcnt(0)" ::: "memory");
-#pragma unroll
-        for (int d = 0; d < 8; ++d)
-#pragma unroll
-          for (int r = 0; r < 16; ++r) o[d][r] *= wsf[crow(r, hi)]; }
-      pv_all<0>(o, vb, pa0, pa1); pv_all<1>(o, vb, pa2, pa3);
-    }
-    asm volatile("s_waitcnt vmcnt(0)" ::: "memory"); __syncthreads();
-  }
+    if (__any(alpha < 1.f)) { if (hi == 0) wsf[r32] = alpha; asm volatile("s_waitcnt lgkmcnt(0)" ::: "memory");
+#pragma unroll
+      for (int d = 0; d < 8; ++d)
+#pragma unroll
+        for (int r = 0; r < 16; ++r) o[d][r] *= wsf[crow(r, hi)]; }
+    const int vb = (int)(uintptr_t)(lds + (j & 3) * 32768 + 16384) + v_rd_base(lane);
+    pv_all(o, vb, paA, paB);
+    pc = pn;
+    if (j + 3 < NT) asm volatile("s_waitcnt vmcnt(4) lgkmcnt(0)" ::: "memory"); else asm volatile("s_waitcnt vmcnt(0) lgkmcnt(0)" ::: "memory");
+    __builtin_amdgcn_s_barrier(); asm volatile("" ::: "memory");
   }
 #undef ISSUE
-#undef SOFF
+#undef QK
   if (hi == 0) wsf[r32] = l_reg; asm volatile("s_waitcnt lgkmcnt(0)" ::: "memory");
   LAS float* X = (LAS float*)(lds + wq * 32768);
   if (comp == 1) {
@@ -825,7 +823,6 @@
   }
   __syncthreads();
 }
-#undef KSWZ
 #undef SBAR
 }
 
@@ -838,7 +835,7 @@
         int b, h, seq; long krow0, qrow0;
         if (L < 512) { const int qb = L & 31; h = (L >> 5) & 7; b = L >> 8; seq = RB; krow0 = (long)b * RB; qrow0 = krow0 + qb * 128; }
         else { const int r = L - 512; const int qb = r & 1; h = (r >> 1) & 7; b = r >> 4; seq = CTX; krow0 = (long)b * RB + SEQ; qrow0 = krow0 + qb * 128; }
-        attn2::unit(QKV + qrow0 * 6144 + h * 256, QKV + krow0 * 6144 + 2048 + h * 256, QKV + krow0 * 6144 + 4096 + h * 256, OUT + qrow0 * 2048 + h * 256, seq, lam, gsub, F.lds);
+        attn3::unit(QKV + qrow0 * 6144 + h * 256, QKV + krow0 * 6144 + 2048 + h * 256, QKV + krow0 * 6144 + 4096 + h * 256, OUT + qrow0 * 2048 + h * 256, seq, lam, gsub, F.lds);
     }
 }
 constexpr size_t G_QD = WS_G1, G_KT = WS_G1 + 34 * MiB, G_VT = WS_G1 + 68 * MiB, G_ATT = WS_G1 + 102 * MiB, G_DEC = WS_G1 + 111 * MiB, G_GD = WS_G1 + 113 * MiB;
@@ -848,7 +845,9 @@
     bf16_t* QD = (bf16_t*)(ws + G_QD); bf16_t* KT = (bf16_t*)(ws + G_KT); bf16_t* VT = (bf16_t*)(ws + G_VT); bf16_t* ATT = (bf16_t*)(ws + G_ATT); float* DEC = (float*)(ws + G_DEC);
     const int tid = f_tid, lane = f_lane, w = f_wave, d = tid & 255, th = tid >> 8;
     for (int it = 0;; ++it) { const int unit = (it / rep) * F.G + F.vcu; if (unit >= 1088) break;
-        const int dir = unit & 1, h = (unit >> 1) & 3, uidx = unit >> 3; const int b = uidx >= 68 ? 1 : 0, c = uidx - 68 * b; const bool isctx = c >= 64;
+        const int dir = unit & 1, h = (unit >> 1) & 3; int b, c;
+        if (unit < 1024) { const int lc = unit >> 3; b = lc >> 6; c = lc & 63; } else { const int cc = (unit - 1024) >> 3; b = cc >> 2; c = 64 + (cc & 3); }
+        const int uidx = b * 68 + c; const bool isctx = c >= 64;
         const size_t row0 = (size_t)b * RB + (size_t)c * 64;
         { const int t = tid >> 3, r2 = (tid & 7) * 2; const f32x2 gv = *(const f32x2*)(GD + (row0 + t) * 32 + dir * 16 + r2); gds[t * 16 + r2] = gv.x; gds[t * 16 + r2 + 1] = gv.y; }
 #pragma unroll
@@ -1094,10 +1093,12 @@
         pg8::gemm_phase<pg8::EpiChan, pg8::SchedChan, true>(F.lds, g, S, E);
         if (F.G == 256 && cu >= 32) transpose_part(F, args.in[17], D, D, (bf16_t*)(ws + WS_GMOUT_T), D, cu - 32, 224); else if (F.G != 256) transpose_part(F, args.in[17], D, D, (bf16_t*)(ws + WS_GMOUT_T), D, cu, F.G); SEAM(L0_CH); }
     if (IN(L0_POS)) {
-        { pg8::Gemm g{(const bf16_t*)(ws + WS_PT), BIG, LDH, LDH, 8192}; pg8::SchedPosL S{F.G, cu, REP_POS}; pg8::EpiBf16<0> E{A2, D, 0.00069053396600248786f};
-          pg8::gemm_phase<pg8::EpiBf16<0>, pg8::SchedPosL, true>(F.lds, g, S, E); }
+        { pg8::Gemm g{(const bf16_t*)(ws + WS_PT), BIG, LDP, LDH, 4096}; pg8::SchedPos2 S{F.G, cu, REP_POS}; pg8::EpiF32 E{(float*)(ws + WS_F1), D};
+          pg8::gemm_phase<pg8::EpiF32, pg8::SchedPos2, true>(F.lds, g, S, E); }
         { pg8::Gemm g{(const bf16_t*)(ws + WS_PC), BIG + (size_t)2 * 2048 * LDH, 512, 512, 512}; pg8::SchedPosC S{F.G, cu}; pg8::EpiBf16<0> E{A2, D, 0.0027621358640099515f};
           pg8::gemm_phase<pg8::EpiBf16<0>, pg8::SchedPosC, true>(F.lds, g, S, E); }
+        xcd_barrier(bar);
+        phase_fourier_combine(F, (const float*)(ws + WS_F1), BIG, A2);
         SEAM(L0_POS); }
     if (IN(L0_OUT)) { RESID_GEMM(A2, (const bf16_t*)(ws + WS_FNO_T), D, D, MOD + 2 * D, KS_OUT, 0); SEAM(L0_OUT); }
     FFN_PHASES(0, L0_FMOD, L0_FIN, L0_FOUT, 0)
```

New measurement: 4.793 ms. No clear change (-0.5%).
